# Kernel tuning notes

Hardware: AMD Instinct MI355X
Metric: run time of the kernel (lower is better)

## Reference

```python
"""Hybrid parallel-branch decoder trunk (2 layers).

Each layer:  x += W_out( sum_n sigmoid(G_n h) * (y_n P_n) ),  h = RMSNorm(x)
  with four causal token mixers y_n run in parallel on the same h, all fed by
  ONE combined input projection of h whose columns are partitioned among
  (A) chunked gMLP spatial gating, (B) DSA-style indexer-selected sparse attention,
  (C) chunkwise-parallel mLSTM, (D) gated short convolution, plus the branch gates;
  then x += W_down(relu(W_up RMSNorm(x))^2).
Input  x: (BATCH, SEQ, D_MODEL) float32; per-layer parameters are stacked on a
leading DEPTH axis.  Output: (BATCH, SEQ, D_MODEL).
"""
import jax, jax.numpy as jnp
from jax import lax
import numpy as np

D_MODEL = 1024
BATCH = 4
SEQ = 4096
DEPTH = 2

N_BRANCH = 4
BRANCH_W = 256
SGU_GROUPS = 4
SGU_GD = BRANCH_W // SGU_GROUPS
SGU_CHUNK = 128
ATT_HEADS = 4
ATT_HD = 64
IDX_HEADS = 8
IDX_HD = 64
TOPK_MAX = 256
QBLOCK = 128
ROPE_THETA = 10000.0
MLSTM_HEADS = 4
MLSTM_HD = 64
MLSTM_CHUNK = 128
CONV_WIDTH = 3
D_FF = 4 * D_MODEL
EPS = 1e-6

SPLIT_SIZES = (
    BRANCH_W, BRANCH_W,
    ATT_HEADS * ATT_HD, ATT_HEADS * ATT_HD, ATT_HEADS * ATT_HD,
    IDX_HEADS * IDX_HD, IDX_HD, IDX_HEADS,
    MLSTM_HEADS * MLSTM_HD, MLSTM_HEADS * MLSTM_HD, MLSTM_HEADS * MLSTM_HD, MLSTM_HEADS * MLSTM_HD,
    MLSTM_HEADS, MLSTM_HEADS,
    BRANCH_W, BRANCH_W, BRANCH_W,
    N_BRANCH * D_MODEL,
)
IN_W = sum(SPLIT_SIZES)


def rms_norm(x, g):
    xf = x.astype(jnp.float32)
    y = xf * lax.rsqrt(jnp.mean(xf * xf, axis=-1, keepdims=True) + EPS)
    return (y * g.astype(jnp.float32)).astype(x.dtype)


def layer_norm_nobias(x, g):
    xf = x.astype(jnp.float32)
    mu = jnp.mean(xf, axis=-1, keepdims=True)
    var = jnp.mean(jnp.square(xf - mu), axis=-1, keepdims=True)
    return ((xf - mu) * lax.rsqrt(var + EPS) * g.astype(jnp.float32)).astype(x.dtype)


def rotary(x, pos):
    d = x.shape[-1]
    half = d // 2
    inv = jnp.float32(ROPE_THETA) ** (-jnp.arange(half, dtype=jnp.float32) * 2.0 / d)
    ang = pos.astype(jnp.float32)[:, None] * inv[None, :]
    cos = jnp.cos(ang)[None, :, None, :]
    sin = jnp.sin(ang)[None, :, None, :]
    xf = x.astype(jnp.float32)
    x1, x2 = xf[..., :half], xf[..., half:]
    return jnp.concatenate([x1 * cos - x2 * sin, x2 * cos + x1 * sin], axis=-1).astype(x.dtype)


def sgu_mix(u, v, norm_g, w_s, b_s):
    bn, s, w = v.shape
    v = rms_norm(v, norm_g).reshape(bn, s // SGU_CHUNK, SGU_CHUNK, SGU_GROUPS, SGU_GD)
    mask = jnp.tril(jnp.ones((SGU_CHUNK, SGU_CHUNK), dtype=w_s.dtype))
    mixed = jnp.einsum('gts,bcsgd->bctgd', w_s * mask, v) + b_s.T[:, :, None]
    return u * mixed.reshape(bn, s, w)


def dsa_attention(q, k, v, q_idx, k_idx, w_idx):
    bn, s = q.shape[:2]
    n_sel = min(TOPK_MAX, s // 4)
    nb = s // QBLOCK
    kpos = jnp.arange(s)

    def to_blocks(a):
        return jnp.moveaxis(a.reshape((bn, nb, QBLOCK) + a.shape[2:]), 1, 0)

    def one_block(args):
        blk, qb, qib, wb = args
        tpos = blk * QBLOCK + jnp.arange(QBLOCK)
        rel = jax.nn.relu(jnp.einsum('bqhd,bsd->bqhs', qib, k_idx).astype(jnp.float32) * (IDX_HD ** -0.5))
        score = jnp.einsum('bqh,bqhs->bqs', wb.astype(jnp.float32) * (IDX_HEADS ** -0.5), rel)
        causal = kpos[None, :] <= tpos[:, None]
        score = jnp.where(causal[None], score, -jnp.inf)
        _, idx = lax.top_k(score, n_sel)
        valid = idx <= tpos[None, :, None]
        ks = jax.vmap(lambda a, i: a[i])(k, idx)
        vs = jax.vmap(lambda a, i: a[i])(v, idx)
        logits = jnp.einsum('bqhd,bqkhd->bhqk', qb, ks).astype(jnp.float32) * (ATT_HD ** -0.5)
        logits = jnp.where(valid[:, None], logits, -jnp.inf)
        p = jax.nn.softmax(logits, axis=-1).astype(vs.dtype)
        return jnp.einsum('bhqk,bqkhd->bqhd', p, vs)

    out = lax.map(one_block, (jnp.arange(nb), to_blocks(q), to_blocks(q_idx), to_blocks(w_idx)))
    return jnp.moveaxis(out, 0, 1).reshape(bn, s, -1)


def mlstm_chunkwise(q, k, v, i_pre, f_pre):
    bn, s, nh, d = q.shape
    nc = s // MLSTM_CHUNK
    L = MLSTM_CHUNK

    def chunks(a):
        a = a.astype(jnp.float32).reshape((bn, nc, L) + a.shape[2:])
        return jnp.moveaxis(a, (1, 3), (0, 2))

    xs = (chunks(q), chunks(k * (d ** -0.5)), chunks(v), chunks(i_pre), chunks(f_pre))
    tril = jnp.tril(jnp.ones((L, L), dtype=bool))

    def step(carry, inp):
        c_st, n_st, m_st = carry
        qc, kc, vc, ig, fg = inp
        b = jnp.cumsum(jax.nn.log_sigmoid(fg), axis=-1)
        dmat = jnp.where(tril, b[..., :, None] - b[..., None, :] + ig[..., None, :], -jnp.inf)
        inter = b + m_st[..., None]
        mj = jnp.maximum(inter, jnp.max(dmat, axis=-1))
        a = jnp.exp(dmat - mj[..., None]) * jnp.einsum('bhjd,bhsd->bhjs', qc, kc)
        w_inter = jnp.exp(inter - mj)
        num = w_inter[..., None] * jnp.einsum('bhjd,bhde->bhje', qc, c_st) + jnp.einsum('bhjs,bhse->bhje', a, vc)
        den = w_inter * jnp.einsum('bhjd,bhd->bhj', qc, n_st) + jnp.sum(a, axis=-1)
        h = num / jnp.maximum(jnp.abs(den), jnp.exp(-mj))[..., None]
        b_last = b[..., -1]
        m_new = mj[..., -1]
        wk = jnp.exp(b_last[..., None] - b + ig - m_new[..., None])
        decay = jnp.exp(b_last + m_st - m_new)
        c_new = decay[..., None, None] * c_st + jnp.einsum('bhs,bhsd,bhse->bhde', wk, kc, vc)
        n_new = decay[..., None] * n_st + jnp.einsum('bhs,bhsd->bhd', wk, kc)
        return (c_new, n_new, m_new), h

    init = (jnp.zeros((bn, nh, d, d), jnp.float32), jnp.zeros((bn, nh, d), jnp.float32),
            jnp.zeros((bn, nh), jnp.float32))
    _, hs = lax.scan(step, init, xs)
    return jnp.moveaxis(hs, (0, 2), (1, 3)).reshape(bn, s, nh, d)


def short_conv(b_gate, c_gate, x_in, w):
    z = c_gate * x_in
    y = lax.conv_general_dilated(z, w[:, None, :], window_strides=(1,), padding=[(CONV_WIDTH - 1, 0)],
                                 dimension_numbers=('NWC', 'WIO', 'NWC'), feature_group_count=z.shape[-1])
    return b_gate * y


def hybrid_mixer(h, pos, w_in, sgu_norm, sgu_w, sgu_b, q_norm, k_norm, kidx_norm,
                 i_bias, f_bias, mlstm_norm, conv_w, w_branch, w_out):
    bn, s, _ = h.shape
    proj = h @ w_in
    offsets = np.cumsum(SPLIT_SIZES)[:-1].tolist()
    (a_u, a_v, b_q, b_k, b_v, b_qi, b_ki, b_wi, c_q, c_k, c_v, c_o, c_i, c_f,
     d_b, d_c, d_x, g) = jnp.split(proj, offsets, axis=-1)

    def heads(a, nh):
        return a.reshape(bn, s, nh, -1)

    y_a = sgu_mix(jax.nn.gelu(a_u), jax.nn.gelu(a_v), sgu_norm, sgu_w, sgu_b)
    q = rotary(rms_norm(heads(b_q, ATT_HEADS), q_norm), pos)
    k = rotary(rms_norm(heads(b_k, ATT_HEADS), k_norm), pos)
    v = heads(b_v, ATT_HEADS)
    qi = rotary(heads(b_qi, IDX_HEADS), pos)
    ki = rotary(layer_norm_nobias(b_ki, kidx_norm)[:, :, None, :], pos)[:, :, 0, :]
    y_b = dsa_attention(q, k, v, qi, ki, b_wi)
    hc = mlstm_chunkwise(heads(c_q, MLSTM_HEADS), heads(c_k, MLSTM_HEADS), heads(c_v, MLSTM_HEADS),
                         c_i + i_bias, c_f + f_bias).astype(h.dtype)
    hc = rms_norm(hc, mlstm_norm.reshape(MLSTM_HEADS, MLSTM_HD)).reshape(bn, s, -1)
    y_c = jax.nn.sigmoid(c_o) * hc
    y_d = short_conv(d_b, d_c, d_x, conv_w)
    gates = jax.nn.sigmoid(g.reshape(bn, s, N_BRANCH, D_MODEL))
    merged = gates[:, :, 0] * (y_a @ w_branch[0])
    merged = merged + gates[:, :, 1] * (y_b @ w_branch[1])
    merged = merged + gates[:, :, 2] * (y_c @ w_branch[2])
    merged = merged + gates[:, :, 3] * (y_d @ w_branch[3])
    return merged @ w_out


def squared_relu_mlp(h, w_up, w_down):
    return jnp.square(jax.nn.relu(h @ w_up)) @ w_down


def setup_inputs(seed: int = 0) -> dict:
    key = jax.random.key(seed)
    ks = jax.random.split(key, 20)
    f32 = jnp.float32

    def nrm(k, shape, scale):
        return jax.random.normal(k, shape, f32) * scale

    def gain(k, shape):
        return 1.0 + 0.02 * jax.random.normal(k, shape, f32)

    f_bias = jnp.linspace(3.0, 6.0, MLSTM_HEADS, dtype=f32)[None, :] + 0.1 * jax.random.normal(ks[11], (DEPTH, MLSTM_HEADS), f32)
    return {
        "x": nrm(ks[0], (BATCH, SEQ, D_MODEL), 1.0),
        "ln_mix": gain(ks[1], (DEPTH, D_MODEL)),
        "w_in": nrm(ks[2], (DEPTH, D_MODEL, IN_W), D_MODEL ** -0.5),
        "sgu_norm": gain(ks[3], (DEPTH, BRANCH_W)),
        "sgu_w": nrm(ks[4], (DEPTH, SGU_GROUPS, SGU_CHUNK, SGU_CHUNK), SGU_CHUNK ** -0.5),
        "sgu_b": gain(ks[5], (DEPTH, SGU_GROUPS, SGU_CHUNK)),
        "q_norm": gain(ks[6], (DEPTH, ATT_HD)),
        "k_norm": gain(ks[7], (DEPTH, ATT_HD)),
        "kidx_norm": gain(ks[8], (DEPTH, IDX_HD)),
        "mlstm_i_bias": nrm(ks[10], (DEPTH, MLSTM_HEADS), 0.1),
        "mlstm_f_bias": f_bias,
        "mlstm_norm": gain(ks[12], (DEPTH, MLSTM_HEADS * MLSTM_HD)),
        "conv_w": nrm(ks[13], (DEPTH, CONV_WIDTH, BRANCH_W), CONV_WIDTH ** -0.5),
        "w_branch": nrm(ks[14], (DEPTH, N_BRANCH, BRANCH_W, D_MODEL), BRANCH_W ** -0.5),
        "w_out": nrm(ks[15], (DEPTH, D_MODEL, D_MODEL), D_MODEL ** -0.5),
        "ln_mlp": gain(ks[16], (DEPTH, D_MODEL)),
        "w_up": nrm(ks[17], (DEPTH, D_MODEL, D_FF), D_MODEL ** -0.5),
        "w_down": nrm(ks[18], (DEPTH, D_FF, D_MODEL), D_FF ** -0.5),
    }


def reference(x, ln_mix, w_in, sgu_norm, sgu_w, sgu_b, q_norm, k_norm, kidx_norm,
              mlstm_i_bias, mlstm_f_bias, mlstm_norm, conv_w, w_branch, w_out,
              ln_mlp, w_up, w_down):
    pos = jnp.arange(x.shape[1], dtype=jnp.int32)
    for l in range(DEPTH):
        h = rms_norm(x, ln_mix[l])
        x = x + hybrid_mixer(h, pos, w_in[l], sgu_norm[l], sgu_w[l], sgu_b[l], q_norm[l], k_norm[l],
                             kidx_norm[l], mlstm_i_bias[l], mlstm_f_bias[l], mlstm_norm[l],
                             conv_w[l], w_branch[l], w_out[l])
        h = rms_norm(x, ln_mlp[l])
        x = x + squared_relu_mlp(h, w_up[l], w_down[l])
    return x
```

## Files before the change

### kernel.hip

```cpp
#define MK_MULTI 0
#include <hip/hip_runtime.h>
#include <hip/hip_cooperative_groups.h>
#include <cstdio>
#include <cstdint>
namespace cg = cooperative_groups;

#define LAS __attribute__((address_space(3)))
typedef unsigned short bf16_t;
typedef short bf16x8 __attribute__((ext_vector_type(8)));
typedef float f32x4 __attribute__((ext_vector_type(4)));
typedef float f32x2 __attribute__((ext_vector_type(2)));
typedef unsigned u32x4 __attribute__((ext_vector_type(4)));
typedef unsigned u32x2 __attribute__((ext_vector_type(2)));

constexpr int D = 1024, NB = 4, S = 4096, M = NB * S, DEPTH = 2, FF = 4096, INW = 7760;
constexpr int O_AU = 0, O_AV = 256, O_BQ = 512, O_BK = 768, O_BV = 1024, O_QI = 1280, O_KI = 1792, O_WI = 1856,
              O_CQ = 1864, O_CK = 2120, O_CV = 2376, O_CO = 2632, O_CI = 2888, O_CF = 2892, O_DB = 2896, O_DC = 3152, O_DX = 3408, O_G = 3664;
constexpr int PW = 3840;
constexpr int P_AU = 0, P_AV = 256, P_Q = 512, P_K = 768, P_V = 1024, P_QI = 1280, P_CQ = 1792, P_CK = 2048, P_CV = 2304, P_CO = 2560,
              P_DB = 2816, P_DC = 3072, P_DX = 3328, P_KI = 3584;
constexpr float EPS = 1e-6f;
constexpr int NWAVES = 8, NT = 512;

constexpr size_t MiB = 1u << 20;
constexpr size_t WS_CTL = 0;
constexpr size_t WS_COS = 1 * MiB, WS_SIN = 1 * MiB + 512 * 1024;
constexpr size_t WS_MISC = 2 * MiB;
constexpr size_t WS_SSQA = 3 * MiB, WS_SSQB = 4 * MiB;
constexpr size_t WS_WIN = 5 * MiB;
constexpr size_t WS_WG = WS_WIN + (size_t)PW * D * 2;
constexpr size_t WS_WBR = WS_WG + (size_t)4096 * D * 2;
constexpr size_t WS_WOUT = WS_WBR + (size_t)4 * 1024 * 256 * 2;
constexpr size_t WS_XG = 25 * MiB;
constexpr size_t WS_BIG = 57 * MiB;
constexpr size_t WS_Y = 185 * MiB;
constexpr size_t WS_WUP = WS_Y, WS_WDN = WS_Y + 8 * MiB;
constexpr size_t WS_MG = 217 * MiB;
constexpr size_t WS_MASK = WS_MG, WS_STATE = WS_MG + 8 * MiB;
constexpr size_t WS_END = 249 * MiB;
constexpr int STATE_STRIDE = 4224;
static_assert(WS_WOUT + (size_t)D * D * 2 <= WS_XG && WS_STATE + (size_t)512 * STATE_STRIDE * 4 <= WS_END && WS_END <= 256 * MiB, "d_ws map");

constexpr int LDS_BYTES = 155648;

__device__ __forceinline__ float bf2f(bf16_t v) { return __uint_as_float((unsigned)v << 16); }
__device__ __forceinline__ unsigned f2bf(float f) { unsigned u = __float_as_uint(f); return (u + 0x7fffu + ((u >> 16) & 1u)) >> 16; }
__device__ __forceinline__ unsigned pk2(float lo, float hi) { return f2bf(lo) | (f2bf(hi) << 16); }
__device__ __forceinline__ unsigned cvt_pk_bf16(float lo, float hi) { unsigned r; asm volatile("v_cvt_pk_bf16_f32 %0, %1, %2" : "=v"(r) : "v"(lo), "v"(hi)); return r; }
__device__ __forceinline__ float lo_bf(unsigned w) { return __uint_as_float(w << 16); }
__device__ __forceinline__ float hi_bf(unsigned w) { return __uint_as_float(w & 0xffff0000u); }
__device__ __forceinline__ float wave_sum(float v) {
#pragma unroll
    for (int o = 1; o < 64; o <<= 1) v += __shfl_xor(v, o);
    return v;
}
__device__ __forceinline__ float wave_max(float v) {
#pragma unroll
    for (int o = 1; o < 64; o <<= 1) v = fmaxf(v, __shfl_xor(v, o));
    return v;
}
__device__ __forceinline__ int wave_sum_i(int v) {
#pragma unroll
    for (int o = 1; o < 64; o <<= 1) v += __shfl_xor(v, o);
    return v;
}
__device__ __forceinline__ float sigmoid_f(float x) { return __builtin_amdgcn_rcpf(1.f + __builtin_amdgcn_exp2f(-1.4426950408889634f * x)); }
__device__ __forceinline__ float gelu_tanh_f(float x) { const float u = 0.7978845608028654f * (x + 0.044715f * x * x * x); return x * __builtin_amdgcn_rcpf(1.f + __builtin_amdgcn_exp2f(-2.8853900817779268f * u)); }
__device__ __forceinline__ unsigned fkey(float s) { const unsigned u = __float_as_uint(s); return (u & 0x80000000u) ? ~u : (u | 0x80000000u); }

namespace pg8 {
constexpr int BM = 256, BK = 64, HALF = 128, HTB = HALF * BK * 2, STAGE_BYTES = 8 * HTB, NXCD = 8, WGM = 8;
__host__ __device__ __forceinline__ int lds_byte(int r, int c) { const int st = (r >> 4) * 2 + (c >> 5), rr = r & 15, cc = c & 31, ob = rr * 64 + cc * 2; return st * 1024 + (ob ^ (((ob >> 9) & 1) << 5)); }
__host__ __device__ __forceinline__ void stage_rc(int b, int& R, int& C) { const int st = b / 1024, sb = b % 1024, swz = sb ^ (((sb >> 9) & 1) << 5); R = (st >> 1) * 16 + swz / 64; C = (st & 1) * 32 + (swz % 64) / 2; }
__host__ __device__ __forceinline__ int perm32(int rho) { const int n = rho >> 4, i = rho & 15; return 8 * (i >> 2) + 4 * n + (i & 3); }

struct Unit { int pm, pn, z; };
template <int K_, int LDA_, int LDB_, unsigned APM_, unsigned AZ_, unsigned BPN_, unsigned BZ_> struct Gemm {
    const bf16_t* A; const bf16_t* Bt;
    static constexpr int K = K_, lda = LDA_, ldb = LDB_; static constexpr unsigned aPm = APM_, aZ = AZ_, bPn = BPN_, bZ = BZ_;
};
template <class G> __device__ __forceinline__ const char* pa(const G& g, const Unit& u) { return (const char*)g.A + (size_t)((unsigned)u.pm * G::aPm + (unsigned)u.z * G::aZ); }
template <class G> __device__ __forceinline__ const char* pb(const G& g, const Unit& u) { return (const char*)g.Bt + (size_t)((unsigned)u.pn * G::bPn + (unsigned)u.z * G::bZ); }

struct StaticOrder {
    int nM, nN, nwg, G, c;
    __host__ __device__ void init(int M_, int N_, int G_, int c_) { nM = M_ / BM; nN = N_ / BM; nwg = nM * nN; G = G_; c = c_; }
    __host__ __device__ bool next(int i, Unit& u) const {
        const long L = (long)i * G + c; if (L >= nwg) return false;
        int wgid = (int)L; { const int q = nwg / NXCD, r = nwg % NXCD, xcd = wgid % NXCD, off = wgid / NXCD; wgid = (xcd < r ? xcd * (q + 1) : r * (q + 1) + (xcd - r) * q) + off; }
        const int nig = WGM * nN, gid = wgid / nig, fm = gid * WGM, gsz = (nM - fm) < WGM ? (nM - fm) : WGM;
        u.pm = fm + ((wgid % nig) % gsz); u.pn = (wgid % nig) / gsz; u.z = 0; return true;
    }
};
template <int MODE> struct SuperOrder {
    StaticOrder so;
    __host__ __device__ void init(int G_, int c_) { so.init(M, 1024, G_, c_); }
    __host__ __device__ bool next(int i, Unit& u) const {
        Unit b; if (!so.next(i >> 2, b)) return false;
        const int sub = i & 3; u.pm = b.pm; if (MODE == 0) { u.pn = b.pn; u.z = sub; } else { u.pn = 4 * b.pn + sub; u.z = 0; } return true;
    }
};

template <class Epi, class Sched, bool ALIGN_EPI, class GemmT>
__device__ __forceinline__ void gemm_phase(LAS unsigned char* lds, const GemmT g, const Sched& S, const Epi& E, const int tid) {
    const int wid = __builtin_amdgcn_readfirstlane(tid >> 6), lane = tid & 63, wr = wid >> 2, wc = wid & 3, fr = lane & 15, fq = lane >> 4;
    constexpr int K = GemmT::K, nt = K / BK;
    unsigned voffA[2], voffB[2];
#pragma unroll
    for (int i = 0; i < 2; ++i) { int R, C; stage_rc(tid * 16 + i * 8192, R, C); const int Rb = Epi::PERM ? ((R & ~31) + perm32(R & 31)) : R;
        voffA[i] = (unsigned)(R * GemmT::lda + C) * 2u; voffB[i] = (unsigned)(Rb * GemmT::ldb + C) * 2u; }
    const size_t kstep = (size_t)(BK * 2);
    constexpr size_t hA = (size_t)HALF * GemmT::lda * 2, hB = (size_t)HALF * GemmT::ldb * 2;
    const unsigned ldsw = (unsigned)wid * 1024u;
    const int aoff = lds_byte(wr * 64 + fr, fq * 8), boff = lds_byte(wc * 32 + fr, fq * 8);
#define PG8_SA(b, h) (((b) * 2 + (h)) * HTB)
#define PG8_SB(b, h) ((4 + (b) * 2 + (h)) * HTB)
#define PG8_STAGE(bufoff, gbase, voff) do { _Pragma("unroll") for (int _i = 0; _i < 2; ++_i) \
        __builtin_amdgcn_global_load_lds((const unsigned*)((const char*)(gbase) + (voff)[_i]), (LAS unsigned*)(lds + (bufoff) + ldsw + _i * 8192), 16, 0, 0); } while (0)
#define PG8_LDA(dst, b, h) do { _Pragma("unroll") for (int m = 0; m < 4; ++m) _Pragma("unroll") for (int k = 0; k < 2; ++k) dst[m][k] = *(const LAS bf16x8*)(lds + PG8_SA(b, h) + aoff + m * 2048 + k * 1024); } while (0)
#define PG8_LDB(dst, b, h) do { _Pragma("unroll") for (int n = 0; n < 2; ++n) _Pragma("unroll") for (int k = 0; k < 2; ++k) dst[n][k] = *(const LAS bf16x8*)(lds + PG8_SB(b, h) + boff + n * 2048 + k * 1024); } while (0)
#define PG8_MMA(ai, bj, At, Bt) do { __builtin_amdgcn_s_setprio(1); _Pragma("unroll") for (int m = 0; m < 4; ++m) _Pragma("unroll") for (int n = 0; n < 2; ++n) _Pragma("unroll") for (int k = 0; k < 2; ++k) \
        acc[ai][bj][m][n] = __builtin_amdgcn_mfma_f32_16x16x32_bf16(Bt[n][k], At[m][k], acc[ai][bj][m][n], 0, 0, 0); __builtin_amdgcn_s_setprio(0); } while (0)
#define PG8_WAIT_V(n) asm volatile("s_waitcnt vmcnt(" #n ")" ::: "memory")
#define PG8_WAIT_L(n) asm volatile("s_waitcnt lgkmcnt(" #n ")" ::: "memory")
#define PG8_BAR __builtin_amdgcn_s_barrier()
#define PG8_SCHED __builtin_amdgcn_sched_barrier(0)
    Unit cur, nxt; int ui = 0;
    if (!S.next(0, cur)) return;
    f32x4 acc[2][2][4][2];
#pragma unroll
    for (int a = 0; a < 2; ++a)
#pragma unroll
        for (int b = 0; b < 2; ++b)
#pragma unroll
            for (int m = 0; m < 4; ++m)
#pragma unroll
                for (int n = 0; n < 2; ++n) acc[a][b][m][n] = (f32x4){0.f, 0.f, 0.f, 0.f};
    bf16x8 At[4][2], B0[2][2], B1[2][2];
    const char* cA = pa(g, cur); const char* cB = pb(g, cur);
    PG8_STAGE(PG8_SB(0, 0), cB, voffB); PG8_STAGE(PG8_SB(0, 1), cB + hB, voffB); PG8_STAGE(PG8_SA(0, 0), cA, voffA); PG8_STAGE(PG8_SA(0, 1), cA + hA, voffA);
    if (wr == 1) PG8_BAR;
    PG8_WAIT_V(2); PG8_BAR;
    PG8_STAGE(PG8_SB(1, 0), cB + kstep, voffB); PG8_STAGE(PG8_SA(1, 0), cA + kstep, voffA); PG8_STAGE(PG8_SB(1, 1), cB + hB + kstep, voffB);
    PG8_WAIT_V(6); PG8_BAR;
    for (;;) {
        const bool has_next = S.next(ui + 1, nxt);
        const char* nA = has_next ? pa(g, nxt) : cA; const char* nB = has_next ? pb(g, nxt) : cB;
#pragma unroll 1
        for (int t = 0; t < nt; t += 2) {
            const bool last = (t == nt - 2);
            const char* a1 = cA + (size_t)(t + 1) * kstep;
            const char* a2 = last ? nA : cA + (size_t)(t + 2) * kstep; const char* b2 = last ? nB : cB + (size_t)(t + 2) * kstep;
            const char* a3 = a2 + kstep; const char* b3 = b2 + kstep;
            PG8_LDB(B0, 0, 0); PG8_LDB(B1, 0, 1); PG8_SCHED; PG8_LDA(At, 0, 0); PG8_STAGE(PG8_SA(1, 1), a1 + hA, voffA);
            PG8_WAIT_V(8); PG8_WAIT_L(0); PG8_BAR; PG8_MMA(0, 0, At, B0); PG8_MMA(0, 1, At, B1); PG8_BAR; PG8_SCHED;
            PG8_LDA(At, 0, 1); PG8_STAGE(PG8_SB(0, 0), b2, voffB); PG8_STAGE(PG8_SB(0, 1), b2 + hB, voffB); PG8_STAGE(PG8_SA(0, 0), a2, voffA);
            PG8_WAIT_V(8); PG8_WAIT_L(0); PG8_BAR; PG8_MMA(1, 0, At, B0); PG8_MMA(1, 1, At, B1); PG8_BAR; PG8_SCHED;
            PG8_LDB(B0, 1, 0); PG8_LDB(B1, 1, 1); PG8_SCHED; PG8_LDA(At, 1, 0); PG8_STAGE(PG8_SA(0, 1), a2 + hA, voffA);
            PG8_WAIT_V(8); PG8_WAIT_L(0); PG8_BAR; PG8_MMA(0, 0, At, B0); PG8_MMA(0, 1, At, B1); PG8_BAR; PG8_SCHED;
            PG8_LDA(At, 1, 1); PG8_STAGE(PG8_SB(1, 0), b3, voffB); PG8_STAGE(PG8_SB(1, 1), b3 + hB, voffB); PG8_STAGE(PG8_SA(1, 0), a3, voffA);
            PG8_WAIT_V(8); PG8_WAIT_L(0); PG8_BAR; PG8_MMA(1, 0, At, B0); PG8_MMA(1, 1, At, B1); PG8_BAR; PG8_SCHED;
        }
        if constexpr (ALIGN_EPI) { if (wr == 0) PG8_BAR; }
        { int fr2 = fr, fq2 = fq; asm volatile("" : "+v"(fr2), "+v"(fq2)); E(acc, cur, wr, wc, fr2, fq2); }
        if (!has_next) break;
#pragma unroll
        for (int a = 0; a < 2; ++a)
#pragma unroll
            for (int b = 0; b < 2; ++b)
#pragma unroll
                for (int m = 0; m < 4; ++m)
#pragma unroll
                    for (int n = 0; n < 2; ++n) acc[a][b][m][n] = (f32x4){0.f, 0.f, 0.f, 0.f};
        cur = nxt; cA = nA; cB = nB; ++ui;
        if constexpr (ALIGN_EPI) { if (wr == 1) PG8_BAR; }
    }
    PG8_WAIT_V(0);
    if constexpr (!ALIGN_EPI) { if (wr == 0) PG8_BAR; }
    PG8_BAR;
#undef PG8_SA
#undef PG8_SB
#undef PG8_STAGE
#undef PG8_LDA
#undef PG8_LDB
#undef PG8_MMA
#undef PG8_WAIT_V
#undef PG8_WAIT_L
#undef PG8_BAR
#undef PG8_SCHED
}
}
namespace epi {
using pg8::Unit;
typedef f32x4 Acc[2][2][4][2];

__device__ __forceinline__ float row_scale(const float* ssq, int row) {
    const f32x4* sp = (const f32x4*)(ssq + (size_t)row * 16);
    const f32x4 a = sp[0], b = sp[1], c = sp[2], d = sp[3];
    const float t = ((a[0] + a[1]) + (a[2] + a[3])) + ((b[0] + b[1]) + (b[2] + b[3])) + ((c[0] + c[1]) + (c[2] + c[3])) + ((d[0] + d[1]) + (d[2] + d[3]));
    return rsqrtf(t * (1.0f / 1024.0f) + EPS);
}
__device__ __forceinline__ u32x4 pack8(const f32x4 a, const f32x4 b) { u32x4 w; w.x = cvt_pk_bf16(a[0], a[1]); w.y = cvt_pk_bf16(a[2], a[3]); w.z = cvt_pk_bf16(b[0], b[1]); w.w = cvt_pk_bf16(b[2], b[3]); return w; }

struct EpiProj {
    static constexpr bool PERM = true;
    bf16_t* P; float* misc; const float* ssq; const float* cs; const float* sn; const float* gt;     bf16_t* VT;     bf16_t* KI;     bf16_t* CVT;     float* ssqv;
    __device__ __forceinline__ void operator()(const Acc& acc, const Unit& u, int wr, int wc, int fr, int fq) const {
        const int T = u.pn; const int row0 = u.pm * 256 + wr * 64 + fr;
        if (T == 2 || T == 3 || T == 5 || T == 6 || T == 14) {
            if (T == 14 && wc >= 2) return;
            if (T == 14 && wc == 1) {
                if (fq < 2) {
#pragma unroll
                    for (int ai = 0; ai < 2; ++ai)
#pragma unroll
                        for (int m = 0; m < 4; ++m) { const int row = row0 + ai * 128 + m * 16; const float rs = row_scale(ssq, row);
                            float* mp = misc + (size_t)row * 16 + 8 * fq; *(f32x4*)mp = acc[ai][0][m][0] * rs; *(f32x4*)(mp + 4) = acc[ai][0][m][1] * rs; }
                }
                return;
            }
            const int mode = (T == 14) ? 2 : (T <= 3 ? 1 : 0);
            const float* gp = gt + 64 * ((T == 2) ? 0 : (T == 3) ? 1 : 2);
            f32x4 g1[2], g2[2];
#pragma unroll
            for (int n = 0; n < 2; ++n) { if (mode) { g1[n] = *(const f32x4*)(gp + 8 * fq + 4 * n); g2[n] = *(const f32x4*)(gp + 32 + 8 * fq + 4 * n); } else { g1[n] = (f32x4){1.f, 1.f, 1.f, 1.f}; g2[n] = g1[n]; } }
#pragma unroll
            for (int ai = 0; ai < 2; ++ai)
#pragma unroll
                for (int m = 0; m < 4; ++m) {
                    const int row = row0 + ai * 128 + m * 16; const float rs = row_scale(ssq, row); const int pos = row & (S - 1);
                    f32x4 x1[2], x2[2];
#pragma unroll
                    for (int n = 0; n < 2; ++n) { x1[n] = acc[ai][0][m][n] * rs; x2[n] = acc[ai][1][m][n] * rs; }
                    if (mode == 2) {
                        float s = 0.f;
#pragma unroll
                        for (int n = 0; n < 2; ++n) s += (x1[n][0] + x1[n][1]) + (x1[n][2] + x1[n][3]) + (x2[n][0] + x2[n][1]) + (x2[n][2] + x2[n][3]);
                        s += __shfl_xor(s, 16); s += __shfl_xor(s, 32); const float mu = s * (1.f / 64.f);
#pragma unroll
                        for (int n = 0; n < 2; ++n) { x1[n] = x1[n] - mu; x2[n] = x2[n] - mu; }
                    }
                    if (mode) {
                        float q = 0.f;
#pragma unroll
                        for (int n = 0; n < 2; ++n) { const f32x4 a = x1[n] * x1[n], b = x2[n] * x2[n]; q += (a[0] + a[1]) + (a[2] + a[3]) + (b[0] + b[1]) + (b[2] + b[3]); }
                        q += __shfl_xor(q, 16); q += __shfl_xor(q, 32); const float rr = rsqrtf(q * (1.f / 64.f) + EPS);
#pragma unroll
                        for (int n = 0; n < 2; ++n) { x1[n] = x1[n] * rr * g1[n]; x2[n] = x2[n] * rr * g2[n]; }
                    }
                    f32x4 o1[2], o2[2];
#pragma unroll
                    for (int n = 0; n < 2; ++n) { const f32x4 c = *(const f32x4*)(cs + (size_t)pos * 32 + 8 * fq + 4 * n), s = *(const f32x4*)(sn + (size_t)pos * 32 + 8 * fq + 4 * n);
                        o1[n] = x1[n] * c - x2[n] * s; o2[n] = x2[n] * c + x1[n] * s; }
                    bf16_t* op = P + (size_t)row * PW + 256 * T + 64 * wc + 8 * fq;
                    *(u32x4*)op = pack8(o1[0], o1[1]); *(u32x4*)(op + 32) = pack8(o2[0], o2[1]);
                    if (T == 14) { bf16_t* kp = KI + (size_t)row * 64 + 8 * fq; *(u32x4*)kp = pack8(o1[0], o1[1]); *(u32x4*)(kp + 32) = pack8(o2[0], o2[1]); }
                }
            return;
        }
        const int act = (T <= 1) ? 1 : 0; const float sc = (T == 8) ? 0.125f : 1.0f;
#pragma unroll
        for (int ai = 0; ai < 2; ++ai)
#pragma unroll
            for (int m = 0; m < 4; ++m) {
                const int row = row0 + ai * 128 + m * 16; const float rs = row_scale(ssq, row) * sc;
                bf16_t* op = P + (size_t)row * PW + 256 * T + 32 * wc + 8 * fq; float qv = 0.f;
#pragma unroll
                for (int bj = 0; bj < 2; ++bj) { f32x4 v0 = acc[ai][bj][m][0] * rs, v1 = acc[ai][bj][m][1] * rs;
                    if (act) {
#pragma unroll
                        for (int e = 0; e < 4; ++e) { v0[e] = gelu_tanh_f(v0[e]); v1[e] = gelu_tanh_f(v1[e]); }
                        const f32x4 a2 = v0 * v0, b2 = v1 * v1; qv += ((a2[0] + a2[1]) + (a2[2] + a2[3])) + ((b2[0] + b2[1]) + (b2[2] + b2[3])); }
                    *(u32x4*)(op + bj * 128) = pack8(v0, v1);
                    if (T == 4 || T == 9) { bf16_t* vp = (T == 4 ? VT : CVT) + ((size_t)((row >> 12) * 256 + bj * 128 + 32 * wc + 8 * fq)) * S + (row & (S - 1));
#pragma unroll
                        for (int e = 0; e < 4; ++e) { vp[(size_t)e * S] = (bf16_t)f2bf(v0[e]); vp[(size_t)(4 + e) * S] = (bf16_t)f2bf(v1[e]); } } }
                if (T == 1) { qv += __shfl_xor(qv, 16); qv += __shfl_xor(qv, 32); if (fq == 0) ssqv[(size_t)row * 4 + wc] = qv; }
            }
    }
};

struct EpiPlain {
    static constexpr bool PERM = true;
    bf16_t* O; int ldc; int zcols;
    __device__ __forceinline__ void operator()(const Acc& acc, const Unit& u, int wr, int wc, int fr, int fq) const {
        const int row0 = u.pm * 256 + wr * 64 + fr; const int col0 = u.z * zcols + u.pn * 256 + 32 * wc + 8 * fq;
#pragma unroll
        for (int ai = 0; ai < 2; ++ai)
#pragma unroll
            for (int m = 0; m < 4; ++m) { bf16_t* op = O + (size_t)(row0 + ai * 128 + m * 16) * ldc + col0;
#pragma unroll
                for (int bj = 0; bj < 2; ++bj) *(u32x4*)(op + bj * 128) = pack8(acc[ai][bj][m][0], acc[ai][bj][m][1]); }
    }
};

struct EpiGate {
    static constexpr bool PERM = true;
    bf16_t* MG; const bf16_t* BR; const float* ssq;
    __device__ __forceinline__ void operator()(const Acc& acc, const Unit& u, int wr, int wc, int fr, int fq) const {
        const int row0 = u.pm * 256 + wr * 64 + fr; const int ch0 = u.pn * 64 + 16 * wc + 4 * fq;
#pragma unroll
        for (int ai = 0; ai < 2; ++ai)
#pragma unroll
            for (int m = 0; m < 4; ++m) {
                const int row = row0 + ai * 128 + m * 16; const float rs = row_scale(ssq, row);
                const bf16_t* bp = BR + (size_t)row * 4096 + ch0; f32x4 o = (f32x4){0.f, 0.f, 0.f, 0.f};
#pragma unroll
                for (int bj = 0; bj < 2; ++bj)
#pragma unroll
                    for (int n = 0; n < 2; ++n) { const u32x2 w = *(const u32x2*)(bp + (2 * bj + n) * 1024); const f32x4 a = acc[ai][bj][m][n] * rs;
                        o[0] += sigmoid_f(a[0]) * lo_bf(w.x); o[1] += sigmoid_f(a[1]) * hi_bf(w.x); o[2] += sigmoid_f(a[2]) * lo_bf(w.y); o[3] += sigmoid_f(a[3]) * hi_bf(w.y); }
                u32x2 ow; ow.x = cvt_pk_bf16(o[0], o[1]); ow.y = cvt_pk_bf16(o[2], o[3]);
                *(u32x2*)(MG + (size_t)row * 1024 + ch0) = ow;
            }
    }
};

struct EpiResid {
    static constexpr bool PERM = true;
    const float* res; float* out; bf16_t* XG; const float* gain; float* ssq;
    __device__ __forceinline__ void operator()(const Acc& acc, const Unit& u, int wr, int wc, int fr, int fq) const {
        const int row0 = u.pm * 256 + wr * 64 + fr; const int col0 = u.pn * 256 + 32 * wc + 8 * fq;
        f32x4 gv[2][2];
#pragma unroll
        for (int bj = 0; bj < 2; ++bj)
#pragma unroll
            for (int n = 0; n < 2; ++n) gv[bj][n] = gain ? *(const f32x4*)(gain + col0 + bj * 128 + 4 * n) : (f32x4){1.f, 1.f, 1.f, 1.f};
#pragma unroll
        for (int ai = 0; ai < 2; ++ai)
#pragma unroll
            for (int m = 0; m < 4; ++m) {
                const int row = row0 + ai * 128 + m * 16; const size_t off = (size_t)row * 1024 + col0; float q = 0.f;
#pragma unroll
                for (int bj = 0; bj < 2; ++bj) {
                    const f32x4 r0 = *(const f32x4*)(res + off + bj * 128), r1 = *(const f32x4*)(res + off + bj * 128 + 4);
                    const f32x4 x0 = r0 + acc[ai][bj][m][0], x1 = r1 + acc[ai][bj][m][1];
                    *(f32x4*)(out + off + bj * 128) = x0; *(f32x4*)(out + off + bj * 128 + 4) = x1;
                    const f32x4 a = x0 * x0, b = x1 * x1; q += ((a[0] + a[1]) + (a[2] + a[3])) + ((b[0] + b[1]) + (b[2] + b[3]));
                    *(u32x4*)(XG + off + bj * 128) = pack8(x0 * gv[bj][0], x1 * gv[bj][1]);
                }
                q += __shfl_xor(q, 16); q += __shfl_xor(q, 32);
                if (fq == 0) ssq[(size_t)row * 16 + 4 * u.pn + wc] = q;
            }
    }
};

struct EpiUp {
    static constexpr bool PERM = true;
    bf16_t* H; const float* ssq;
    __device__ __forceinline__ void operator()(const Acc& acc, const Unit& u, int wr, int wc, int fr, int fq) const {
        const int row0 = u.pm * 256 + wr * 64 + fr; const int col0 = u.pn * 256 + 32 * wc + 8 * fq;
#pragma unroll
        for (int ai = 0; ai < 2; ++ai)
#pragma unroll
            for (int m = 0; m < 4; ++m) { const int row = row0 + ai * 128 + m * 16; const float rs = row_scale(ssq, row); bf16_t* op = H + (size_t)row * FF + col0;
#pragma unroll
                for (int bj = 0; bj < 2; ++bj) { f32x4 v0 = acc[ai][bj][m][0] * rs, v1 = acc[ai][bj][m][1] * rs;
#pragma unroll
                    for (int e = 0; e < 4; ++e) { v0[e] = fmaxf(v0[e], 0.f); v1[e] = fmaxf(v1[e], 0.f); }
                    *(u32x4*)(op + bj * 128) = pack8(v0 * v0, v1 * v1); } }
    }
};
}
struct Args {
    const float* in[18]; float* out; unsigned char* ws; int ph_lo, ph_hi; int coop, pad;
};
struct Frame { LAS unsigned char* lds; int tid, lane, wave, G, vcu; };
constexpr int PTR_OFF = LDS_BYTES - 512;
enum { I_X = 0, I_LN_MIX, I_W_IN, I_SGU_NORM, I_SGU_W, I_SGU_B, I_Q_NORM, I_K_NORM, I_KIDX_NORM, I_I_BIAS, I_F_BIAS, I_MNORM, I_CONV_W, I_W_BRANCH, I_W_OUT, I_LN_MLP, I_W_UP, I_W_DOWN, I_OUT, I_WS };
__device__ __forceinline__ unsigned char* ptr_at(const Frame& F, int i) { const LAS unsigned* p = (const LAS unsigned*)(F.lds + PTR_OFF) + 2 * i;
    const unsigned lo = __builtin_amdgcn_readfirstlane(p[0]), hi = __builtin_amdgcn_readfirstlane(p[1]);
    typedef __attribute__((address_space(1))) unsigned char* gptr_t;
    return (unsigned char*)(gptr_t)(((unsigned long long)hi << 32) | lo); }
#define INP(i) ((const float*)ptr_at(F, (i)))
#define WSP(off) (ptr_at(F, I_WS) + (off))
constexpr size_t WS_GT = 512 * 1024;
__device__ __forceinline__ size_t maskt_idx(int m, int w) { const int b = m >> 12, t = m & (S - 1); return ((size_t)(b * 64 + (w >> 1)) * S + t) * 2 + (w & 1); }


#define XB_TMO      128
#define XB_XCNT(j)  (256  + 64 * (j))
#define XB_XSUB(j)  (1280 + 64 * (j))
#define XB_XGEN(j)  (2304 + 64 * (j))
#define XB_TOP      3328
#define XB_TOPGEN   3392
#define XCD_BAR_WORDS 3456
#define XB_SPIN_CAP (1u << 22)
constexpr size_t WS_BAR = 64 * 1024;
constexpr size_t CTL_ZERO_BYTES = 128 * 1024;
__device__ __forceinline__ unsigned xb_ld(unsigned* p)              { return __hip_atomic_load(p, __ATOMIC_RELAXED, __HIP_MEMORY_SCOPE_AGENT); }
__device__ __forceinline__ unsigned xb_add(unsigned* p, unsigned v) { return __hip_atomic_fetch_add(p, v, __ATOMIC_RELAXED, __HIP_MEMORY_SCOPE_AGENT); }
__device__ __forceinline__ unsigned xb_xcc_id() { return (unsigned)__builtin_amdgcn_s_getreg((3 << 11) | 20) & 0xFu; }
#define XB_SPIN(cond, bar) do { unsigned _sp = 0; while (cond) { __builtin_amdgcn_s_sleep(1); \
    if ((++_sp & 255u) == 0u) { if (xb_ld(&(bar)[XB_TMO])) break; if (_sp > XB_SPIN_CAP) { atomicAdd(&(bar)[XB_TMO], 1u); break; } } } } while (0)
struct XcdBarrier { unsigned* bar; unsigned x; volatile LAS unsigned* st; };
__device__ __forceinline__ XcdBarrier xcd_barrier_post(unsigned* bar, volatile LAS unsigned* st) {
    XcdBarrier b; b.bar = bar; b.x = xb_xcc_id(); b.st = st;
    if (threadIdx.x == 0) (void)xb_add(&bar[XB_XCNT(b.x)], 1u);
    return b;
}
__device__ __forceinline__ void xcd_barrier_complete(unsigned* bar, unsigned x, unsigned& nloc, unsigned& nx) {
    const unsigned G = gridDim.x * gridDim.y * gridDim.z;
    unsigned sum, cnt, mine, sp = 0u;
    for (;;) {
        sum = 0u; cnt = 0u; mine = 0u;
#pragma unroll
        for (unsigned j = 0; j < 16; ++j) { const unsigned c = xb_ld(&bar[XB_XCNT(j)]); sum += c; cnt += (c > 0u) ? 1u : 0u; mine = (j == x) ? c : mine; }
        if (sum == G) break;
        __builtin_amdgcn_s_sleep(1);
        if ((++sp & 255u) == 0u) { if (xb_ld(&bar[XB_TMO])) break; if (sp > XB_SPIN_CAP) { atomicAdd(&bar[XB_TMO], 1u); break; } }
    }
    nloc = mine > 0u ? mine : 1u; nx = cnt > 0u ? cnt : 1u;
}
__device__ __forceinline__ void xcd_barrier(const XcdBarrier& b) {
    asm volatile("s_waitcnt vmcnt(0)" ::: "memory");
    __syncthreads();
    if (threadIdx.x == 0) {
        unsigned* bar = b.bar;
        __builtin_amdgcn_s_waitcnt(0);
        unsigned nloc = b.st[0], nx = b.st[1];
        if (nloc == 0u) { xcd_barrier_complete(bar, b.x, nloc, nx); b.st[0] = nloc; b.st[1] = nx; }
        const unsigned old = xb_add(&bar[XB_XSUB(b.x)], 1u);
        const unsigned gen = old / nloc;
        if (old + 1u == (gen + 1u) * nloc) {
            __builtin_amdgcn_fence(__ATOMIC_RELEASE, "agent");
            asm volatile("s_waitcnt vmcnt(0)" ::: "memory");
            const unsigned og = xb_add(&bar[XB_TOP], 1u);
            const unsigned tg = og / nx;
            if (og + 1u == (tg + 1u) * nx) xb_add(&bar[XB_TOPGEN], 1u);
            else XB_SPIN(xb_ld(&bar[XB_TOPGEN]) == tg, bar);
            __builtin_amdgcn_fence(__ATOMIC_ACQUIRE, "agent");
            xb_add(&bar[XB_XGEN(b.x)], 1u);
            asm volatile("s_waitcnt vmcnt(0)" ::: "memory");
        } else {
            XB_SPIN(xb_ld(&bar[XB_XGEN(b.x)]) == gen, bar);
            __builtin_amdgcn_fence(__ATOMIC_ACQUIRE, "agent");
            asm volatile("s_waitcnt vmcnt(0)" ::: "memory");
        }
    }
    __syncthreads();
}

__device__ __forceinline__ int win_src(int p) {
    const int T = p >> 8, q = p & 255, bj = q >> 7, wc = (q >> 5) & 3, j = q & 31, hd = 64 * wc + 32 * bj + j;
    switch (T) {
        case 0: return O_AU + q; case 1: return O_AV + q; case 2: return O_BQ + hd; case 3: return O_BK + hd; case 4: return O_BV + q;
        case 5: return O_QI + hd; case 6: return O_QI + 256 + hd; case 7: return O_CQ + q; case 8: return O_CK + q; case 9: return O_CV + q;
        case 10: return O_CO + q; case 11: return O_DB + q; case 12: return O_DC + q; case 13: return O_DX + q;
        default: break;
    }
    if (wc == 0) return O_KI + 32 * bj + j;
    if (wc == 1 && bj == 0 && j < 16) return j < 8 ? O_WI + j : (j < 12 ? O_CI + (j - 8) : O_CF + (j - 12));
    return -1;
}
__device__ __forceinline__ int wg_src(int p) {
    const int pn = p >> 8, q = p & 255, bj = q >> 7, wc = (q >> 5) & 3, fq = (q >> 3) & 3, n = (q >> 2) & 1, e = q & 3;
    return O_G + (2 * bj + n) * 1024 + 64 * pn + 16 * wc + 4 * fq + e;
}
template <int MAP>
__device__ __forceinline__ void conv_item(const float* W, int K, int srcN, bf16_t* WT, LAS float* scr, int item, int nrows, int lane) {
    const int nblk = nrows / 32, kb = item / nblk, nb = item % nblk, k0 = 64 * kb, n0 = 32 * nb;
    const int nn = n0 + (lane & 31); const int src = MAP == 0 ? nn : (MAP == 1 ? win_src(nn) : wg_src(nn));
    float wv_[32]; const float* wp_ = W + (size_t)(k0 + (lane >> 5)) * srcN + (src >= 0 ? src : 0);
#pragma unroll
    for (int i = 0; i < 32; ++i) wv_[i] = __builtin_nontemporal_load(wp_ + (size_t)(2 * i) * srcN);
#pragma unroll
    for (int i = 0; i < 32; ++i) scr[(2 * i + (lane >> 5)) * 33 + (lane & 31)] = src >= 0 ? wv_[i] : 0.f;
    asm volatile("s_waitcnt lgkmcnt(0)" ::: "memory");
    const int c = lane & 7;
#pragma unroll
    for (int j = 0; j < 4; ++j) { const int n = (lane >> 3) + 8 * j; const LAS float* s = scr + (8 * c) * 33 + n;
        u32x4 o; o.x = pk2(s[0 * 33], s[1 * 33]); o.y = pk2(s[2 * 33], s[3 * 33]); o.z = pk2(s[4 * 33], s[5 * 33]); o.w = pk2(s[6 * 33], s[7 * 33]);
        *(u32x4*)(WT + (size_t)(n0 + n) * K + k0 + 8 * c) = o; }
    asm volatile("s_waitcnt lgkmcnt(0)" ::: "memory");
}
__device__ __forceinline__ void convert_mix_weights(Frame& F, int l) {

    LAS float* scr = (LAS float*)(F.lds + F.wave * 16384);
    const int gw = F.vcu * NWAVES + F.wave, NGW = F.G * NWAVES;
    constexpr int I_WIN = (D / 64) * (PW / 32), I_WG = (D / 64) * (4096 / 32), I_BR = (256 / 64) * (1024 / 32), I_OUT = (D / 64) * (D / 32);
    constexpr int NIT = I_WIN + I_WG + 4 * I_BR + I_OUT;
    const float* win = INP(I_W_IN) + (size_t)l * D * INW;
    for (int it = gw; it < NIT; it += NGW) {
        int r = it;
        if (r < I_WIN) { conv_item<1>(win, D, INW, ((bf16_t*)WSP(WS_WIN)), scr, r, PW, F.lane); continue; } r -= I_WIN;
        if (r < I_WG) { conv_item<2>(win, D, INW, ((bf16_t*)WSP(WS_WG)), scr, r, 4096, F.lane); continue; } r -= I_WG;
        if (r < 4 * I_BR) { const int nb = r / I_BR; conv_item<0>(INP(I_W_BRANCH) + ((size_t)l * 4 + nb) * 256 * D, 256, D, ((bf16_t*)WSP(WS_WBR)) + (size_t)nb * 1024 * 256, scr, r % I_BR, 1024, F.lane); continue; } r -= 4 * I_BR;
        conv_item<0>(INP(I_W_OUT) + (size_t)l * D * D, D, D, ((bf16_t*)WSP(WS_WOUT)), scr, r, D, F.lane);
    }
}
__device__ __forceinline__ void convert_mlp_weights(Frame& F, int l) {

    LAS float* scr = (LAS float*)(F.lds + F.wave * 16384);
    const int gw = F.vcu * NWAVES + F.wave, NGW = F.G * NWAVES;
    constexpr int I_UP = (D / 64) * (FF / 32), I_DN = (FF / 64) * (D / 32);
    for (int it = gw; it < I_UP + I_DN; it += NGW) {
        if (it < I_UP) conv_item<0>(INP(I_W_UP) + (size_t)l * D * FF, D, FF, ((bf16_t*)WSP(WS_WUP)), scr, it, FF, F.lane);
        else conv_item<0>(INP(I_W_DOWN) + (size_t)l * FF * D, FF, D, ((bf16_t*)WSP(WS_WDN)), scr, it - I_UP, D, F.lane);
    }
}
__device__ __forceinline__ void prologue_rows(Frame& F) {
    float* COS = (float*)WSP(WS_COS); float* SIN = (float*)WSP(WS_SIN); float* SSQA = (float*)WSP(WS_SSQA); bf16_t* XG = (bf16_t*)WSP(WS_XG); const float* x = INP(I_X); const float* ln_mix = INP(I_LN_MIX);
    const int gt = F.vcu * NT + F.tid, NGT = F.G * NT;
    for (int i = gt; i < S * 32; i += NGT) { const int pos = i >> 5, k = i & 31; const float inv = powf(10000.f, -(float)k * 2.0f / 64.f); const float ang = (float)pos * inv; COS[i] = cosf(ang); SIN[i] = sinf(ang); }
    const int gw = F.vcu * NWAVES + F.wave, NGW = F.G * NWAVES;
    for (int m = gw; m < M; m += NGW) {
        const f32x4* xr = (const f32x4*)(x + (size_t)m * D) + F.lane; const f32x4* gr = (const f32x4*)ln_mix + F.lane;
        unsigned long long* o8 = (unsigned long long*)(XG + (size_t)m * D) + F.lane;
#pragma unroll
        for (int j = 0; j < 4; ++j) { const f32x4 v = xr[64 * j], g = gr[64 * j]; float s = (v[0] * v[0] + v[1] * v[1]) + (v[2] * v[2] + v[3] * v[3]);
            s += __shfl_xor(s, 1); s += __shfl_xor(s, 2); s += __shfl_xor(s, 4); s += __shfl_xor(s, 8);
            if ((F.lane & 15) == 0) SSQA[(size_t)m * 16 + 4 * j + (F.lane >> 4)] = s;
            o8[64 * j] = (unsigned long long)pk2(v[0] * g[0], v[1] * g[1]) | ((unsigned long long)pk2(v[2] * g[2], v[3] * g[3]) << 32); }
    }
}

__device__ __forceinline__ void sgu_simple(Frame& F, int l) {
    bf16_t* PROJ = (bf16_t*)WSP(WS_BIG); bf16_t* Y = (bf16_t*)WSP(WS_Y); const float* sgu_norm = INP(I_SGU_NORM); const float* sgu_w = INP(I_SGU_W); const float* sgu_b = INP(I_SGU_B);
    LAS float* r_s = (LAS float*)F.lds; LAS float* vn = r_s + 128;
    const float* gain = sgu_norm + l * 256; const float* sw = sgu_w + (size_t)l * 4 * 128 * 128; const float* sb = sgu_b + l * 4 * 128;
    for (int item = F.vcu; item < 512; item += F.G) {
        const int g = item & 3, m0 = (item >> 2) * 128;
        for (int i = 0; i < 16; ++i) { const int tok = F.wave * 16 + i; const u32x2 w = *(const u32x2*)(PROJ + (size_t)(m0 + tok) * PW + P_AV + 4 * F.lane);
            const float a = lo_bf(w.x), b = hi_bf(w.x), c = lo_bf(w.y), d = hi_bf(w.y); const float ss = wave_sum((a * a + b * b) + (c * c + d * d));
            if (F.lane == 0) r_s[tok] = rsqrtf(ss * (1.f / 256.f) + EPS); }
        __syncthreads();
        for (int idx = F.tid; idx < 8192; idx += NT) { const int s = idx >> 6, d = idx & 63; vn[idx] = bf2f(PROJ[(size_t)(m0 + s) * PW + P_AV + g * 64 + d]) * r_s[s] * gain[g * 64 + d]; }
        __syncthreads();
        const int d = F.tid & 63, tq = F.tid >> 6;
        for (int tl = tq; tl < 128; tl += 8) { const float* w = sw + ((size_t)g * 128 + tl) * 128; float acc = 0.f;
            for (int s = 0; s <= tl; ++s) acc = fmaf(w[s], vn[s * 64 + d], acc);
            acc += sb[g * 128 + tl];
            Y[(size_t)(m0 + tl) * D + g * 64 + d] = (bf16_t)f2bf(bf2f(PROJ[(size_t)(m0 + tl) * PW + P_AU + g * 64 + d]) * acc); }
        __syncthreads();
    }
}
__device__ __forceinline__ void conv_simple(Frame& F, int l) {
    bf16_t* PROJ = (bf16_t*)WSP(WS_BIG); bf16_t* Y = (bf16_t*)WSP(WS_Y); const float* conv_w = INP(I_CONV_W);
    const float* cw = conv_w + l * 3 * 256;
    for (int i = F.vcu * NT + F.tid; i < M * 256; i += F.G * NT) { const int m = i >> 8, c = i & 255, t = m & (S - 1); float acc = 0.f;
#pragma unroll
        for (int j = 0; j < 3; ++j) { const int tt = t - 2 + j; if (tt >= 0) { const size_t r = (size_t)(m - 2 + j) * PW; acc = fmaf(cw[j * 256 + c], bf2f(PROJ[r + P_DC + c]) * bf2f(PROJ[r + P_DX + c]), acc); } }
        Y[(size_t)m * D + 768 + c] = (bf16_t)f2bf(bf2f(PROJ[(size_t)m * PW + P_DB + c]) * acc); }
}
__device__ __forceinline__ void indexer_simple(Frame& F) {
    float* MISC = (float*)WSP(WS_MISC); unsigned* MASK = (unsigned*)WSP(WS_MASK); bf16_t* PROJ = (bf16_t*)WSP(WS_BIG);
    LAS float* sc = (LAS float*)F.lds; LAS int* red = (LAS int*)(sc + 4096); LAS unsigned* msk = (LAS unsigned*)(red + 16);
    for (int m = F.vcu; m < M; m += F.G) {
        const int t = m & (S - 1), b0 = m - t, n = t + 1;
        if (n <= 256) { if (F.tid < 128) { const int lo = 32 * F.tid; MASK[maskt_idx(m, F.tid)] = (lo + 32 <= n) ? 0xffffffffu : (lo >= n ? 0u : ((1u << (n - lo)) - 1u)); } continue; }
        float qreg[8], wh[8];
#pragma unroll
        for (int h = 0; h < 8; ++h) { qreg[h] = bf2f(PROJ[(size_t)m * PW + P_QI + h * 64 + F.lane]); wh[h] = MISC[(size_t)m * 16 + h] * 0.35355339059327373f; }
        for (int s0 = 0; s0 < n; s0 += NT) {
            const int s = s0 + F.tid, sc_ = s < n ? s : n - 1; const u32x4* kr = (const u32x4*)(PROJ + (size_t)(b0 + sc_) * PW + P_KI);
            float kf[64];
#pragma unroll
            for (int i = 0; i < 8; ++i) { const u32x4 w = kr[i]; kf[8 * i] = lo_bf(w.x); kf[8 * i + 1] = hi_bf(w.x); kf[8 * i + 2] = lo_bf(w.y); kf[8 * i + 3] = hi_bf(w.y); kf[8 * i + 4] = lo_bf(w.z); kf[8 * i + 5] = hi_bf(w.z); kf[8 * i + 6] = lo_bf(w.w); kf[8 * i + 7] = hi_bf(w.w); }
            float acc = 0.f;
#pragma unroll
            for (int h = 0; h < 8; ++h) { float d0 = 0.f, d1 = 0.f;
#pragma unroll
                for (int e = 0; e < 64; e += 2) { d0 = fmaf(__builtin_bit_cast(float, __builtin_amdgcn_readlane(__builtin_bit_cast(int, qreg[h]), e)), kf[e], d0);
                                                   d1 = fmaf(__builtin_bit_cast(float, __builtin_amdgcn_readlane(__builtin_bit_cast(int, qreg[h]), e + 1)), kf[e + 1], d1); }
                acc += wh[h] * fmaxf((d0 + d1) * 0.125f, 0.f); }
            if (s < n) sc[s] = acc;
        }
        __syncthreads();
        unsigned Tk = 0u;
        for (int bit = 31; bit >= 0; --bit) {
            const unsigned cand = Tk | (1u << bit); int c = 0;
            for (int s = F.tid; s < n; s += NT) c += (fkey(sc[s]) >= cand) ? 1 : 0;
            c = wave_sum_i(c); if (F.lane == 0) red[F.wave] = c; __syncthreads();
            int tot = 0;
#pragma unroll
            for (int w = 0; w < 8; ++w) tot += red[w];
            __syncthreads();
            if (tot >= 256) Tk = cand;
        }
        int cg_ = 0, ce = 0;
        for (int s = F.tid; s < n; s += NT) { const unsigned k = fkey(sc[s]); cg_ += k > Tk ? 1 : 0; ce += k == Tk ? 1 : 0; }
        cg_ = wave_sum_i(cg_); ce = wave_sum_i(ce); if (F.lane == 0) { red[F.wave] = cg_; red[8 + F.wave] = ce; }
        if (F.tid < 128) msk[F.tid] = 0u;
        __syncthreads();
        int ngt = 0, neq = 0;
#pragma unroll
        for (int w = 0; w < 8; ++w) { ngt += red[w]; neq += red[8 + w]; }
        const bool all_eq = (ngt + neq == 256);
        for (int s = F.tid; s < n; s += NT) { const unsigned k = fkey(sc[s]); if (k > Tk || (all_eq && k == Tk)) atomicOr((unsigned*)&msk[s >> 5], 1u << (s & 31)); }
        __syncthreads();
        if (!all_eq && F.tid == 0) { int need = 256 - ngt; for (int s = 0; s < n && need > 0; ++s) if (fkey(sc[s]) == Tk) { msk[s >> 5] |= 1u << (s & 31); --need; } }
        __syncthreads();
        if (F.tid < 128) MASK[maskt_idx(m, F.tid)] = msk[F.tid];
        __syncthreads();
    }
}
__device__ __forceinline__ void attn_simple(Frame& F) {
    unsigned* MASK = (unsigned*)WSP(WS_MASK); bf16_t* PROJ = (bf16_t*)WSP(WS_BIG); bf16_t* Y = (bf16_t*)WSP(WS_Y);
    LAS unsigned* msk = (LAS unsigned*)F.lds; LAS int* sel = (LAS int*)(msk + 128); LAS float* lg = (LAS float*)(sel + 256); LAS int* nsel = (LAS int*)(lg + 4 * 256);
    for (int m = F.vcu; m < M; m += F.G) {
        const int t = m & (S - 1), b0 = m - t;
        if (F.tid < 128) msk[F.tid] = MASK[maskt_idx(m, F.tid)];
        __syncthreads();
        if (F.tid == 0) { int c = 0; for (int w = 0; w < 128; ++w) { unsigned bits = msk[w]; while (bits) { const int i = __builtin_ctz(bits); if (c < 256) sel[c] = 32 * w + i; ++c; bits &= bits - 1; } } nsel[0] = c < 256 ? c : 256; }
        __syncthreads();
        const int ns = nsel[0], h = F.wave & 3, part = F.wave >> 2;
        const float q = bf2f(PROJ[(size_t)m * PW + P_Q + h * 64 + F.lane]);
        for (int j = part; j < ns; j += 2) { const float d = wave_sum(q * bf2f(PROJ[(size_t)(b0 + sel[j]) * PW + P_K + h * 64 + F.lane])); if (F.lane == 0) lg[h * 256 + j] = d * 0.125f; }
        __syncthreads();
        if (F.wave < 4) {
            float mx = -INFINITY; for (int j = F.lane; j < ns; j += 64) mx = fmaxf(mx, lg[h * 256 + j]); mx = wave_max(mx);
            float sm = 0.f; for (int j = F.lane; j < ns; j += 64) sm += __expf(lg[h * 256 + j] - mx); sm = wave_sum(sm);
            float o = 0.f; for (int j = 0; j < ns; ++j) o = fmaf(__expf(lg[h * 256 + j] - mx), bf2f(PROJ[(size_t)(b0 + sel[j]) * PW + P_V + h * 64 + F.lane]), o);
            Y[(size_t)m * D + 256 + h * 64 + F.lane] = (bf16_t)f2bf(o / sm);
        }
        __syncthreads();
    }
}
__device__ __forceinline__ void mlstm1_simple(Frame& F, int l) {
    float* MISC = (float*)WSP(WS_MISC); float* STATE = (float*)WSP(WS_STATE); bf16_t* PROJ = (bf16_t*)WSP(WS_BIG); const float* i_bias = INP(I_I_BIAS); const float* f_bias = INP(I_F_BIAS);
    LAS float* bs = (LAS float*)F.lds; LAS float* ig = bs + 128; LAS float* wk = ig + 128; LAS float* kt = wk + 128; LAS float* vt = kt + 128 * 64;
    for (int item = F.vcu; item < 512; item += F.G) {
        const int bh = item >> 5, c = item & 31, b = bh >> 2, h = bh & 3, m0 = b * S + c * 128;
        if (F.tid < 128) { const float f = MISC[(size_t)(m0 + F.tid) * 16 + 12 + h] + f_bias[l * 4 + h]; bs[F.tid] = fminf(f, 0.f) - log1pf(__expf(-fabsf(f))); ig[F.tid] = MISC[(size_t)(m0 + F.tid) * 16 + 8 + h] + i_bias[l * 4 + h]; }
        for (int idx = F.tid; idx < 8192; idx += NT) { const int s = idx >> 6, d = idx & 63; kt[idx] = bf2f(PROJ[(size_t)(m0 + s) * PW + P_CK + h * 64 + d]); vt[idx] = bf2f(PROJ[(size_t)(m0 + s) * PW + P_CV + h * 64 + d]); }
        __syncthreads();
        if (F.tid == 0) { float a = 0.f; for (int s = 0; s < 128; ++s) { a += bs[s]; bs[s] = a; } }
        __syncthreads();
        const float B = bs[127];
        if (F.tid < 128) wk[F.tid] = __expf(B - bs[F.tid] + ig[F.tid]);
        __syncthreads();
        const int e = F.tid & 63, dq = F.tid >> 6; float acc[8];
#pragma unroll
        for (int i = 0; i < 8; ++i) acc[i] = 0.f;
        for (int s = 0; s < 128; ++s) { const float kv = wk[s] * vt[s * 64 + e];
#pragma unroll
            for (int i = 0; i < 8; ++i) acc[i] = fmaf(kt[s * 64 + dq * 8 + i], kv, acc[i]); }
        float* st = STATE + (size_t)item * STATE_STRIDE;
#pragma unroll
        for (int i = 0; i < 8; ++i) st[e * 64 + dq * 8 + i] = acc[i];
        if (F.tid < 64) { float a = 0.f; for (int s = 0; s < 128; ++s) a = fmaf(wk[s], kt[s * 64 + F.tid], a); st[4096 + F.tid] = a; }
        if (F.tid == 0) st[4160] = B;
        __syncthreads();
    }
}
__device__ __forceinline__ void mlstm2_simple(Frame& F, int l) {
    float* MISC = (float*)WSP(WS_MISC); float* STATE = (float*)WSP(WS_STATE); bf16_t* PROJ = (bf16_t*)WSP(WS_BIG); bf16_t* Y = (bf16_t*)WSP(WS_Y); const float* i_bias = INP(I_I_BIAS); const float* f_bias = INP(I_F_BIAS); const float* mnorm = INP(I_MNORM);
    LAS float* Cs = (LAS float*)F.lds; LAS float* ns = Cs + 4096; LAS float* bs = ns + 64; LAS float* ig = bs + 128; LAS float* A = ig + 128;
    LAS float* qt = A + 128 * 128; LAS float* kt = qt + 128 * 65;
    for (int item = F.vcu; item < 512; item += F.G) {
        const int bh = item >> 5, c = item & 31, b = bh >> 2, h = bh & 3, m0 = b * S + c * 128;
        { float Cv[8]; float nv = 0.f;
#pragma unroll
          for (int k = 0; k < 8; ++k) Cv[k] = 0.f;
          for (int cc = 0; cc < c; ++cc) { const float* st = STATE + (size_t)(bh * 32 + cc) * STATE_STRIDE; const float dec = __expf(st[4160]);
#pragma unroll
              for (int k = 0; k < 8; ++k) Cv[k] = fmaf(dec, Cv[k], st[F.tid + NT * k]);
              if (F.tid < 64) nv = fmaf(dec, nv, st[4096 + F.tid]); }
#pragma unroll
          for (int k = 0; k < 8; ++k) Cs[F.tid + NT * k] = Cv[k];
          if (F.tid < 64) ns[F.tid] = nv; }
        if (F.tid < 128) { const float f = MISC[(size_t)(m0 + F.tid) * 16 + 12 + h] + f_bias[l * 4 + h]; bs[F.tid] = fminf(f, 0.f) - log1pf(__expf(-fabsf(f))); ig[F.tid] = MISC[(size_t)(m0 + F.tid) * 16 + 8 + h] + i_bias[l * 4 + h]; }
        for (int idx = F.tid; idx < 8192; idx += NT) { const int s = idx >> 6, d = idx & 63; qt[s * 65 + d] = bf2f(PROJ[(size_t)(m0 + s) * PW + P_CQ + h * 64 + d]); kt[s * 65 + d] = bf2f(PROJ[(size_t)(m0 + s) * PW + P_CK + h * 64 + d]); }
        __syncthreads();
        if (F.tid == 0) { float a = 0.f; for (int s = 0; s < 128; ++s) { a += bs[s]; bs[s] = a; } }
        __syncthreads();
        { const int s = F.tid & 127, jq = F.tid >> 7;
          for (int j = jq; j < 128; j += 4) { float v = 0.f;
              if (s <= j) { float d = 0.f;
#pragma unroll 16
                  for (int k = 0; k < 64; ++k) d = fmaf(qt[j * 65 + k], kt[s * 65 + k], d);
                  v = __expf(bs[j] - bs[s] + ig[s]) * d; }
              A[j * 128 + s] = v; } }
        __syncthreads();
        LAS float* vt = kt;
        for (int idx = F.tid; idx < 8192; idx += NT) { const int s = idx >> 6, d = idx & 63; vt[idx] = bf2f(PROJ[(size_t)(m0 + s) * PW + P_CV + h * 64 + d]); }
        __syncthreads();
        const int e = F.lane; const float gn = mnorm[l * 256 + h * 64 + e];
        for (int j = F.wave; j < 128; j += 8) {
            float num = 0.f, qn = 0.f, sa = 0.f;
            for (int d = 0; d < 64; ++d) { const float qd = qt[j * 65 + d]; num = fmaf(qd, Cs[d * 64 + e], num); qn = fmaf(qd, ns[d], qn); }
            const float eb = __expf(bs[j]); num *= eb; qn *= eb;
            for (int s = 0; s <= j; ++s) { const float a = A[j * 128 + s]; num = fmaf(a, vt[s * 64 + e], num); sa += a; }
            const float hv = num / fmaxf(fabsf(qn + sa), 1.f);
            const float r = rsqrtf(wave_sum(hv * hv) * (1.f / 64.f) + EPS);
            const size_t row = (size_t)(m0 + j);
            Y[row * D + 512 + h * 64 + e] = (bf16_t)f2bf(sigmoid_f(bf2f(PROJ[row * PW + P_CO + h * 64 + e])) * hv * r * gn);
        }
        __syncthreads();
    }
}
typedef float f32x16 __attribute__((ext_vector_type(16)));
constexpr size_t WS_VT = WS_BIG + 120 * MiB;
constexpr float LOG2E = 1.4426950408889634f;

__device__ __forceinline__ void attn_mfma(Frame& F, int l) {
    const unsigned long long* MASKT = (const unsigned long long*)WSP(WS_MASK); const bf16_t* PROJ = (const bf16_t*)WSP(WS_BIG); const bf16_t* VT = (const bf16_t*)WSP(WS_VT);
    bf16_t* Y = (bf16_t*)WSP(WS_Y); const float* gt = (const float*)WSP(WS_GT) + l * 192;
    const int lane = F.lane, r32 = lane & 31, hi = lane >> 5, grp = F.wave >> 2, w4 = F.wave & 3, lg = F.tid & 255;
    const float mq = wave_max(fabsf(gt[lane])), mk = wave_max(fabsf(gt[64 + lane]));
    const float c1 = 0.125f * LOG2E, c2 = 8.f * mq * mk * 1.01f * LOG2E;
    constexpr int ROWB = 144, TILEB = 64 * ROWB;
    LAS unsigned char* gb = F.lds + grp * 4 * TILEB;
    LAS float* comb = (LAS float*)(F.lds + 8 * TILEB);
    const int srow0 = lg >> 3, sc0 = lg & 7;
    for (int item = F.vcu; item < 256; item += F.G) {
        const int bh = item >> 4, sidx = item & 15, b = bh >> 2, h = bh & 3;
#pragma unroll 1
        for (int half = 0; half < 2; ++half) {
            const int qb = half == 0 ? sidx : 31 - sidx, q0 = qb * 128, ntl = qb + 1;
            const int qrow = b * S + q0 + w4 * 32 + r32, tq = q0 + w4 * 32 + r32;
            bf16x8 qf[4];
#pragma unroll
            for (int s = 0; s < 4; ++s) qf[s] = *(const bf16x8*)(PROJ + (size_t)qrow * PW + P_Q + h * 64 + 16 * s + 8 * hi);
            f32x16 o0, o1;
#pragma unroll
            for (int r = 0; r < 16; ++r) { o0[r] = 0.f; o1[r] = 0.f; }
            float lsum = 0.f;
            const bf16_t* kbase = PROJ + (size_t)(b * S + srow0) * PW + P_K + h * 64 + sc0 * 8;
            const bf16_t* vbase = VT + (size_t)(b * 256 + h * 64 + srow0) * S + sc0 * 8;
            const unsigned long long* mbase = MASKT + (size_t)(b * 64) * S + tq;
            u32x4 kr0, kr1, vr0, vr1; unsigned long long mw, mwn = 0ull;
            { const int t = grp; kr0 = *(const u32x4*)(kbase + (size_t)t * 64 * PW); kr1 = *(const u32x4*)(kbase + (size_t)(t * 64 + 32) * PW);
              vr0 = *(const u32x4*)(vbase + t * 64); vr1 = *(const u32x4*)(vbase + 32 * S + t * 64); mw = mbase[(size_t)t * S];
              LAS unsigned char* kb = gb; LAS unsigned char* vb = gb + TILEB;
              *(LAS u32x4*)(kb + srow0 * ROWB + sc0 * 16) = kr0; *(LAS u32x4*)(kb + (srow0 + 32) * ROWB + sc0 * 16) = kr1;
              *(LAS u32x4*)(vb + srow0 * ROWB + sc0 * 16) = vr0; *(LAS u32x4*)(vb + (srow0 + 32) * ROWB + sc0 * 16) = vr1; }
            __syncthreads();
#pragma unroll 1
            for (int i = 0; i < ntl; ++i) {
                const int cur = i & 1; const bool more = (i + 1 < ntl);
                if (more) { const int t = 2 * (i + 1) + grp; kr0 = *(const u32x4*)(kbase + (size_t)t * 64 * PW); kr1 = *(const u32x4*)(kbase + (size_t)(t * 64 + 32) * PW);
                    vr0 = *(const u32x4*)(vbase + t * 64); vr1 = *(const u32x4*)(vbase + 32 * S + t * 64); mwn = mbase[(size_t)t * S]; }
                const LAS unsigned char* kb = gb + cur * 2 * TILEB; const LAS unsigned char* vb = kb + TILEB;
                f32x16 p0, p1;
#pragma unroll
                for (int r = 0; r < 16; ++r) { p0[r] = 0.f; p1[r] = 0.f; }
#pragma unroll
                for (int s = 0; s < 4; ++s) {
                    const bf16x8 k0 = *(const LAS bf16x8*)(kb + r32 * ROWB + 32 * s + 16 * hi), k1 = *(const LAS bf16x8*)(kb + (32 + r32) * ROWB + 32 * s + 16 * hi);
                    p0 = __builtin_amdgcn_mfma_f32_32x32x16_bf16(k0, qf[s], p0, 0, 0, 0); p1 = __builtin_amdgcn_mfma_f32_32x32x16_bf16(k1, qf[s], p1, 0, 0, 0);
                }
                const unsigned sh0 = (unsigned)mw >> (4 * hi), sh1 = (unsigned)(mw >> 32) >> (4 * hi);
#pragma unroll
                for (int r = 0; r < 16; ++r) { const int cb = (r & 3) + 8 * (r >> 2);
                    const float e0 = __builtin_amdgcn_exp2f(p0[r] * c1 - c2), e1 = __builtin_amdgcn_exp2f(p1[r] * c1 - c2);
                    p0[r] = ((sh0 >> cb) & 1u) ? e0 : 0.f; p1[r] = ((sh1 >> cb) & 1u) ? e1 : 0.f; lsum += p0[r] + p1[r]; }
#pragma unroll
                for (int ks = 0; ks < 4; ++ks) {
                    u32x4 pw;
                    if (ks < 2) { pw.x = cvt_pk_bf16(p0[8 * ks + 0], p0[8 * ks + 1]); pw.y = cvt_pk_bf16(p0[8 * ks + 2], p0[8 * ks + 3]); pw.z = cvt_pk_bf16(p0[8 * ks + 4], p0[8 * ks + 5]); pw.w = cvt_pk_bf16(p0[8 * ks + 6], p0[8 * ks + 7]); }
                    else { const int k2 = ks - 2; pw.x = cvt_pk_bf16(p1[8 * k2 + 0], p1[8 * k2 + 1]); pw.y = cvt_pk_bf16(p1[8 * k2 + 2], p1[8 * k2 + 3]); pw.z = cvt_pk_bf16(p1[8 * k2 + 4], p1[8 * k2 + 5]); pw.w = cvt_pk_bf16(p1[8 * k2 + 6], p1[8 * k2 + 7]); }
                    const bf16x8 pf = __builtin_bit_cast(bf16x8, pw);
                    const int vo = 64 * (ks >> 1) + 32 * (ks & 1) + 8 * hi;
                    const u32x2 a0 = *(const LAS u32x2*)(vb + r32 * ROWB + vo), a1 = *(const LAS u32x2*)(vb + r32 * ROWB + vo + 16);
                    const u32x2 b0 = *(const LAS u32x2*)(vb + (32 + r32) * ROWB + vo), b1 = *(const LAS u32x2*)(vb + (32 + r32) * ROWB + vo + 16);
                    const u32x4 va = {a0.x, a0.y, a1.x, a1.y}, vb4 = {b0.x, b0.y, b1.x, b1.y};
                    o0 = __builtin_amdgcn_mfma_f32_32x32x16_bf16(__builtin_bit_cast(bf16x8, va), pf, o0, 0, 0, 0);
                    o1 = __builtin_amdgcn_mfma_f32_32x32x16_bf16(__builtin_bit_cast(bf16x8, vb4), pf, o1, 0, 0, 0);
                }
                if (more) { LAS unsigned char* kn = gb + (cur ^ 1) * 2 * TILEB; LAS unsigned char* vn = kn + TILEB;
                    *(LAS u32x4*)(kn + srow0 * ROWB + sc0 * 16) = kr0; *(LAS u32x4*)(kn + (srow0 + 32) * ROWB + sc0 * 16) = kr1;
                    *(LAS u32x4*)(vn + srow0 * ROWB + sc0 * 16) = vr0; *(LAS u32x4*)(vn + (srow0 + 32) * ROWB + sc0 * 16) = vr1; mw = mwn; }
                __syncthreads();
            }
            if (grp == 1) { LAS float* cw = comb + w4 * 33 * 64 + lane;
#pragma unroll
                for (int r = 0; r < 16; ++r) { cw[r * 64] = o0[r]; cw[(16 + r) * 64] = o1[r]; }
                cw[32 * 64] = lsum; }
            __syncthreads();
            if (grp == 0) { const LAS float* cw = comb + w4 * 33 * 64 + lane;
#pragma unroll
                for (int r = 0; r < 16; ++r) { o0[r] += cw[r * 64]; o1[r] += cw[(16 + r) * 64]; }
                lsum += cw[32 * 64]; lsum += __shfl_xor(lsum, 32); const float inv = 1.f / lsum;
                bf16_t* yp = Y + (size_t)qrow * D + 256 + h * 64 + 4 * hi;
#pragma unroll
                for (int g4 = 0; g4 < 4; ++g4) { u32x2 w0, w1;
                    w0.x = cvt_pk_bf16(o0[4 * g4] * inv, o0[4 * g4 + 1] * inv); w0.y = cvt_pk_bf16(o0[4 * g4 + 2] * inv, o0[4 * g4 + 3] * inv);
                    w1.x = cvt_pk_bf16(o1[4 * g4] * inv, o1[4 * g4 + 1] * inv); w1.y = cvt_pk_bf16(o1[4 * g4 + 2] * inv, o1[4 * g4 + 3] * inv);
                    *(u32x2*)(yp + 8 * g4) = w0; *(u32x2*)(yp + 32 + 8 * g4) = w1; } }
            __syncthreads();
        }
    }
}

constexpr size_t WS_KI = 234 * MiB;
template <int J, unsigned MSK>
__device__ __forceinline__ void tr_stage(unsigned (&a)[32]) {
#pragma unroll
    for (int k = 0; k < 32; ++k) if ((k & J) == 0) { const unsigned t = (a[k] ^ (a[k + J] >> J)) & MSK; a[k] ^= t; a[k + J] ^= (t << J); }
}
__device__ __forceinline__ void transpose32(unsigned (&a)[32]) {
    tr_stage<16, 0x0000FFFFu>(a); tr_stage<8, 0x00FF00FFu>(a); tr_stage<4, 0x0F0F0F0Fu>(a); tr_stage<2, 0x33333333u>(a); tr_stage<1, 0x55555555u>(a);
}
__device__ __forceinline__ int wave_total_i(int v) {
    v += __builtin_amdgcn_update_dpp(0, v, 0x111, 0xf, 0xf, false);
    v += __builtin_amdgcn_update_dpp(0, v, 0x112, 0xf, 0xf, false);
    v += __builtin_amdgcn_update_dpp(0, v, 0x114, 0xf, 0xf, false);
    v += __builtin_amdgcn_update_dpp(0, v, 0x118, 0xf, 0xf, false);
    v += __builtin_amdgcn_update_dpp(0, v, 0x142, 0xa, 0xf, false);
    v += __builtin_amdgcn_update_dpp(0, v, 0x143, 0xc, 0xf, false);
    return __builtin_amdgcn_readlane(v, 63);
}
__device__ __forceinline__ void indexer_mfma(Frame& F) {
    const float* MISC = (const float*)WSP(WS_MISC); unsigned long long* MASKT = (unsigned long long*)WSP(WS_MASK); const bf16_t* PROJ = (const bf16_t*)WSP(WS_BIG); const bf16_t* KI = (const bf16_t*)WSP(WS_KI);
    LAS float* sc = (LAS float*)F.lds;
    const int lane = F.lane, r32 = lane & 31, hi = lane >> 5, wv = F.wave;
    for (int pi = F.vcu; pi < 1024; pi += F.G) {
        const int b = pi >> 8, pp = pi & 255;
#pragma unroll 1
        for (int half = 0; half < 2; ++half) {
            const int t0 = 8 * (half == 0 ? pp : 511 - pp), m0 = b * S + t0, tq = t0 + wv;
            unsigned long long myword = 0ull;
            if (t0 + 8 <= 256) {
                const int lo = 64 * lane; myword = (tq >= lo + 63) ? ~0ull : (tq < lo ? 0ull : ((2ull << (tq - lo)) - 1ull));
                MASKT[(size_t)(b * 64 + lane) * S + tq] = myword;
                continue;
            }
            const int nmax = t0 + 8, ntile = (nmax + 31) >> 5;
            bf16x8 qa[2][4]; float wq[2][4][4];
#pragma unroll
            for (int i = 0; i < 2; ++i) {
                const bf16_t* qp = PROJ + (size_t)(m0 + 4 * i + (r32 >> 3)) * PW + P_QI + (r32 & 7) * 64 + 8 * hi;
#pragma unroll
                for (int s = 0; s < 4; ++s) qa[i][s] = *(const bf16x8*)(qp + 16 * s);
#pragma unroll
                for (int qq = 0; qq < 4; ++qq) { const f32x4 w4 = *(const f32x4*)(MISC + (size_t)(m0 + 4 * i + qq) * 16 + 4 * hi);
#pragma unroll
                    for (int e = 0; e < 4; ++e) wq[i][qq][e] = w4[e] * (0.125f * 0.35355339059327373f); }
            }
            bf16x8 kring[4][4];
#define IDX_LOADK(u_, j_) do { const int key_ = 32 * (j_) + r32; const int krow_ = key_ < nmax ? key_ : nmax - 1; const bf16_t* kp_ = KI + (size_t)(b * S + krow_) * 64 + 8 * hi; \
    _Pragma("unroll") for (int s_ = 0; s_ < 4; ++s_) kring[u_][s_] = *(const bf16x8*)(kp_ + 16 * s_); } while (0)
#pragma unroll
            for (int u = 0; u < 4; ++u) IDX_LOADK(u, wv + 8 * u);
            for (int jb = wv; jb < ntile; jb += 32) {
#pragma unroll
                for (int u = 0; u < 4; ++u) {
                    const int j = jb + 8 * u;
                    if (j < ntile) {
                        const int key = 32 * j + r32;
                        bf16x8 kb[4];
#pragma unroll
                        for (int s = 0; s < 4; ++s) kb[s] = kring[u][s];
                        IDX_LOADK(u, j + 32);
#pragma unroll
                        for (int i = 0; i < 2; ++i) {
                            f32x16 d;
#pragma unroll
                            for (int r = 0; r < 16; ++r) d[r] = 0.f;
#pragma unroll
                            for (int s = 0; s < 4; ++s) d = __builtin_amdgcn_mfma_f32_32x32x16_bf16(qa[i][s], kb[s], d, 0, 0, 0);
                            float part[4];
#pragma unroll
                            for (int qq = 0; qq < 4; ++qq) { float a = 0.f;
#pragma unroll
                                for (int e = 0; e < 4; ++e) a = fmaf(wq[i][qq][e], fmaxf(d[4 * qq + e], 0.f), a);
                                part[qq] = a; }
                            auto s01 = __builtin_amdgcn_permlane32_swap(__float_as_uint(part[0]), __float_as_uint(part[1]), false, false);
                            auto s23 = __builtin_amdgcn_permlane32_swap(__float_as_uint(part[2]), __float_as_uint(part[3]), false, false);
                            const float v01 = __uint_as_float(s01[0]) + __uint_as_float(s01[1]), v23 = __uint_as_float(s23[0]) + __uint_as_float(s23[1]);
                            const int qA = 4 * i + hi, qB = 4 * i + 2 + hi;
                            sc[qA * 4096 + key] = (key <= t0 + qA) ? v01 : -INFINITY;
                            sc[qB * 4096 + key] = (key <= t0 + qB) ? v23 : -INFINITY;
                        }
                    }
                }
            }
#undef IDX_LOADK
            __syncthreads();
            const int nvalid = 32 * ntile; const LAS float* srow = sc + wv * 4096 + lane;
            unsigned pa[32], pb[32];
#pragma unroll
            for (int r = 0; r < 32; ++r) { const float v = srow[64 * r]; pa[r] = fkey(v) & (unsigned)((64 * r + lane - nvalid) >> 31); }
            transpose32(pa);
            const bool two = nvalid > 2048;
            if (two) {
#pragma unroll
                for (int r = 0; r < 32; ++r) { const float v = srow[64 * (32 + r)]; pb[r] = fkey(v) & (unsigned)((64 * (32 + r) + lane - nvalid) >> 31); }
                transpose32(pb);
            } else {
#pragma unroll
                for (int r = 0; r < 32; ++r) pb[r] = 0u;
            }
            unsigned aA = ~0u, aB = ~0u, Tk = 0u; int base = 0;
#pragma unroll
            for (int bit = 31; bit >= 0; --bit) {
                const unsigned wa = pa[31 - bit], wb = pb[31 - bit];
                const int tot = wave_total_i(__builtin_popcount(wa & aA) + __builtin_popcount(wb & aB));
                const bool take = (base + tot >= 256);
                const unsigned flip = take ? 0u : ~0u;
                aA &= (wa ^ flip); aB &= (wb ^ flip);
                if (take) Tk |= (1u << bit); else base += tot;
            }
            const int ngt = base, neq = wave_total_i(__builtin_popcount(aA) + __builtin_popcount(aB));
            if (ngt + neq == 256) {
#pragma unroll
                for (int r = 0; r < 64; ++r) { const float v = srow[64 * r]; const unsigned k = fkey(v) & (unsigned)((64 * r + lane - nvalid) >> 31);
                    const unsigned long long wsel = __ballot(k >= Tk); if (lane == r) myword = wsel; }
            } else {
                int need = 256 - ngt;
#pragma unroll 1
                for (int r = 0; r < 64; ++r) { const float v = srow[64 * r]; const unsigned k = fkey(v) & (unsigned)((64 * r + lane - nvalid) >> 31);
                    unsigned long long wsel = __ballot(k > Tk), em = __ballot(k == Tk);
                    if (em != 0ull && need > 0) { int c = __builtin_popcountll(em); while (c > need) { em &= ~(1ull << (63 - __builtin_clzll(em))); --c; } need -= c; wsel |= em; }
                    if (lane == r) myword = wsel; }
            }
            MASKT[(size_t)(b * 64 + lane) * S + tq] = myword;
            __syncthreads();
        }
    }
}

constexpr size_t WS_CVT = 236 * MiB;
__device__ __forceinline__ void mlstm2_mfma(Frame& F, int l) {
    const float* MISC = (const float*)WSP(WS_MISC); const float* STATE = (const float*)WSP(WS_STATE); const bf16_t* PROJ = (const bf16_t*)WSP(WS_BIG); const bf16_t* CVT = (const bf16_t*)WSP(WS_CVT);
    bf16_t* Y = (bf16_t*)WSP(WS_Y); const float* i_bias = INP(I_I_BIAS); const float* f_bias = INP(I_F_BIAS); const float* mnorm = INP(I_MNORM);
    const int lane = F.lane, r32 = lane & 31, hi = lane >> 5, grp = F.wave >> 2, w4 = F.wave & 3, lg = F.tid & 255;
    constexpr int KROWB = 144, VROWB = 272, GB = 49152;
    LAS unsigned char* gb = F.lds + grp * GB;
    LAS float* bc = (LAS float*)gb;
    LAS float* gs = bc + 128;
    LAS float* npv = gs + 128;
    LAS float* wsum = npv + 64;
    LAS unsigned char* ct = gb + 2048;
    LAS unsigned char* kt = ct + 9216;
    LAS unsigned char* vt = kt + 18432;
    for (int it0 = 2 * F.vcu; it0 < 512; it0 += 2 * F.G) {
        const int item = it0 + grp, bh = item >> 5, c = item & 31, b = bh >> 2, h = bh & 3, m0 = b * S + c * 128;
        if (lg < 128) { const float f = MISC[(size_t)(m0 + lg) * 16 + 12 + h] + f_bias[l * 4 + h]; bc[lg] = fminf(f, 0.f) - log1pf(__expf(-fabsf(f))); gs[lg] = MISC[(size_t)(m0 + lg) * 16 + 8 + h] + i_bias[l * 4 + h]; }
        if (lg >= 128 && lg < 160) { const int cc = lg - 128; wsum[cc] = (cc < c) ? STATE[(size_t)(bh * 32 + cc) * STATE_STRIDE + 4160] : 0.f; }
        __syncthreads();
        if (lg < 64) {
            float a0 = bc[2 * lane], a1 = bc[2 * lane + 1]; float s = a0 + a1;
#pragma unroll
            for (int o = 1; o < 64; o <<= 1) { const float t = __shfl_up(s, o); if (lane >= o) s += t; }
            const float ex = s - (a0 + a1); const float i0 = gs[2 * lane], i1 = gs[2 * lane + 1];
            bc[2 * lane] = ex + a0; bc[2 * lane + 1] = s; gs[2 * lane] = i0 - (ex + a0); gs[2 * lane + 1] = i1 - s;
            float w = (lane < 32) ? wsum[lane] : 0.f; float suf = w;
#pragma unroll
            for (int o = 1; o < 32; o <<= 1) { const float t = __shfl_down(suf, o); if (lane + o < 32) suf += t; }
            if (lane < 32) wsum[lane] = suf - w;
        }
        __syncthreads();
        { f32x4 a4[4]; float nv = 0.f;
#pragma unroll
          for (int k = 0; k < 4; ++k) a4[k] = (f32x4){0.f, 0.f, 0.f, 0.f};
          for (int cc = 0; cc < c; ++cc) { const float* st = STATE + (size_t)(bh * 32 + cc) * STATE_STRIDE; const float wgt = __expf(wsum[cc]);
#pragma unroll
              for (int k = 0; k < 4; ++k) { const f32x4 v = *(const f32x4*)(st + 4 * (lg + 256 * k)); a4[k] = a4[k] + v * wgt; }
              if (lg < 64) nv = fmaf(wgt, st[4096 + lg], nv); }
#pragma unroll
          for (int k = 0; k < 4; ++k) { const int idx = 4 * (lg + 256 * k), e = idx >> 6, d = idx & 63; u32x2 w; w.x = cvt_pk_bf16(a4[k][0], a4[k][1]); w.y = cvt_pk_bf16(a4[k][2], a4[k][3]); *(LAS u32x2*)(ct + e * KROWB + d * 2) = w; }
          if (lg < 64) npv[lg] = nv; }
#pragma unroll
        for (int k = 0; k < 4; ++k) { const int id = lg + 256 * k, row = id >> 3, ch = id & 7;
            *(LAS u32x4*)(kt + row * KROWB + ch * 16) = *(const u32x4*)(PROJ + (size_t)(m0 + row) * PW + P_CK + h * 64 + ch * 8);
            const int vrow = id >> 4, vch = id & 15;
            *(LAS u32x4*)(vt + vrow * VROWB + vch * 16) = *(const u32x4*)(CVT + (size_t)(b * 256 + h * 64 + vrow) * S + c * 128 + vch * 8); }
        __syncthreads();
        const int j = 32 * w4 + r32, qrow = m0 + j;
        bf16x8 qf[4];
#pragma unroll
        for (int s = 0; s < 4; ++s) qf[s] = *(const bf16x8*)(PROJ + (size_t)qrow * PW + P_CQ + h * 64 + 16 * s + 8 * hi);
        const float bj = bc[j], eb = __expf(bj);
        float qn = 0.f;
#pragma unroll
        for (int s = 0; s < 4; ++s) { const u32x4 w = __builtin_bit_cast(u32x4, qf[s]); const LAS float* np = npv + 16 * s + 8 * hi;
            qn += lo_bf(w.x) * np[0] + hi_bf(w.x) * np[1] + lo_bf(w.y) * np[2] + hi_bf(w.y) * np[3] + lo_bf(w.z) * np[4] + hi_bf(w.z) * np[5] + lo_bf(w.w) * np[6] + hi_bf(w.w) * np[7]; }
        qn += __shfl_xor(qn, 32); qn *= eb;
        f32x16 n0, n1;
#pragma unroll
        for (int r = 0; r < 16; ++r) { n0[r] = 0.f; n1[r] = 0.f; }
#pragma unroll
        for (int ks = 0; ks < 4; ++ks) { const bf16x8 c0 = *(const LAS bf16x8*)(ct + r32 * KROWB + 32 * ks + 16 * hi), c1 = *(const LAS bf16x8*)(ct + (32 + r32) * KROWB + 32 * ks + 16 * hi);
            n0 = __builtin_amdgcn_mfma_f32_32x32x16_bf16(c0, qf[ks], n0, 0, 0, 0); n1 = __builtin_amdgcn_mfma_f32_32x32x16_bf16(c1, qf[ks], n1, 0, 0, 0); }
#pragma unroll
        for (int r = 0; r < 16; ++r) { n0[r] *= eb; n1[r] *= eb; }
        float sa = 0.f;
#pragma unroll 1
        for (int st = 0; st <= w4; ++st) {
            f32x16 p;
#pragma unroll
            for (int r = 0; r < 16; ++r) p[r] = 0.f;
#pragma unroll
            for (int ks = 0; ks < 4; ++ks) { const bf16x8 kf = *(const LAS bf16x8*)(kt + (32 * st + r32) * KROWB + 32 * ks + 16 * hi); p = __builtin_amdgcn_mfma_f32_32x32x16_bf16(kf, qf[ks], p, 0, 0, 0); }
#pragma unroll
            for (int r = 0; r < 16; ++r) { const int s = 32 * st + (r & 3) + 8 * (r >> 2) + 4 * hi; const float a = (s <= j) ? __expf(bj + gs[s]) * p[r] : 0.f; p[r] = a; sa += a; }
#pragma unroll
            for (int k2 = 0; k2 < 2; ++k2) {
                u32x4 pw; pw.x = cvt_pk_bf16(p[8 * k2 + 0], p[8 * k2 + 1]); pw.y = cvt_pk_bf16(p[8 * k2 + 2], p[8 * k2 + 3]); pw.z = cvt_pk_bf16(p[8 * k2 + 4], p[8 * k2 + 5]); pw.w = cvt_pk_bf16(p[8 * k2 + 6], p[8 * k2 + 7]);
                const bf16x8 pf = __builtin_bit_cast(bf16x8, pw);
                const int vo = (32 * st + 16 * k2 + 4 * hi) * 2;
                const u32x2 a0 = *(const LAS u32x2*)(vt + r32 * VROWB + vo), a1 = *(const LAS u32x2*)(vt + r32 * VROWB + vo + 16);
                const u32x2 b0 = *(const LAS u32x2*)(vt + (32 + r32) * VROWB + vo), b1 = *(const LAS u32x2*)(vt + (32 + r32) * VROWB + vo + 16);
                const u32x4 va = {a0.x, a0.y, a1.x, a1.y}, vb4 = {b0.x, b0.y, b1.x, b1.y};
                n0 = __builtin_amdgcn_mfma_f32_32x32x16_bf16(__builtin_bit_cast(bf16x8, va), pf, n0, 0, 0, 0);
                n1 = __builtin_amdgcn_mfma_f32_32x32x16_bf16(__builtin_bit_cast(bf16x8, vb4), pf, n1, 0, 0, 0);
            }
        }
        sa += __shfl_xor(sa, 32);
        const float inv = 1.f / fmaxf(fabsf(qn + sa), 1.f);
        float ss = 0.f;
#pragma unroll
        for (int r = 0; r < 16; ++r) { n0[r] *= inv; n1[r] *= inv; ss += n0[r] * n0[r] + n1[r] * n1[r]; }
        ss += __shfl_xor(ss, 32); const float rr = rsqrtf(ss * (1.f / 64.f) + EPS);
        const float* gp = mnorm + l * 256 + h * 64 + 4 * hi; const bf16_t* op = PROJ + (size_t)qrow * PW + P_CO + h * 64 + 4 * hi; bf16_t* yp = Y + (size_t)qrow * D + 512 + h * 64 + 4 * hi;
#pragma unroll
        for (int g4 = 0; g4 < 4; ++g4) {
            const f32x4 ga = *(const f32x4*)(gp + 8 * g4), gb4 = *(const f32x4*)(gp + 32 + 8 * g4);
            const u32x2 oa = *(const u32x2*)(op + 8 * g4), ob = *(const u32x2*)(op + 32 + 8 * g4);
            u32x2 w0, w1;
            w0.x = cvt_pk_bf16(sigmoid_f(lo_bf(oa.x)) * n0[4 * g4] * rr * ga[0], sigmoid_f(hi_bf(oa.x)) * n0[4 * g4 + 1] * rr * ga[1]);
            w0.y = cvt_pk_bf16(sigmoid_f(lo_bf(oa.y)) * n0[4 * g4 + 2] * rr * ga[2], sigmoid_f(hi_bf(oa.y)) * n0[4 * g4 + 3] * rr * ga[3]);
            w1.x = cvt_pk_bf16(sigmoid_f(lo_bf(ob.x)) * n1[4 * g4] * rr * gb4[0], sigmoid_f(hi_bf(ob.x)) * n1[4 * g4 + 1] * rr * gb4[1]);
            w1.y = cvt_pk_bf16(sigmoid_f(lo_bf(ob.y)) * n1[4 * g4 + 2] * rr * gb4[2], sigmoid_f(hi_bf(ob.y)) * n1[4 * g4 + 3] * rr * gb4[3]);
            *(u32x2*)(yp + 8 * g4) = w0; *(u32x2*)(yp + 32 + 8 * g4) = w1;
        }
        __syncthreads();
    }
}

constexpr size_t WS_SSQV = 244 * MiB;
__device__ __forceinline__ void sgu_mfma(Frame& F, int l) {
    const bf16_t* PROJ = (const bf16_t*)WSP(WS_BIG); bf16_t* Y = (bf16_t*)WSP(WS_Y); const float* SSQV = (const float*)WSP(WS_SSQV);
    const float* gain = INP(I_SGU_NORM) + l * 256; const float* sw = INP(I_SGU_W) + (size_t)l * 4 * 128 * 128; const float* sb = INP(I_SGU_B) + l * 4 * 128;
    const int lane = F.lane, r32 = lane & 31, hi = lane >> 5, dt = F.wave & 1, tt = F.wave >> 1;
    constexpr int VROWB = 272;
    LAS float* r_s = (LAS float*)F.lds;
    LAS unsigned char* vt = F.lds + 512;
    for (int item = F.vcu; item < 512; item += F.G) {
        const int g = item & 3, m0 = (item >> 2) * 128;
        if (F.tid < 128) { const f32x4 q = *(const f32x4*)(SSQV + (size_t)(m0 + F.tid) * 4); r_s[F.tid] = rsqrtf(((q[0] + q[1]) + (q[2] + q[3])) * (1.f / 256.f) + EPS); }
        __syncthreads();
#pragma unroll
        for (int k = 0; k < 2; ++k) { const int id = F.tid + 512 * k, s = id >> 3, d0 = (id & 7) * 8; const float rs = r_s[s];
            const u32x4 w = *(const u32x4*)(PROJ + (size_t)(m0 + s) * PW + P_AV + g * 64 + d0);
            const float v[8] = {lo_bf(w.x), hi_bf(w.x), lo_bf(w.y), hi_bf(w.y), lo_bf(w.z), hi_bf(w.z), lo_bf(w.w), hi_bf(w.w)};
#pragma unroll
            for (int i = 0; i < 8; ++i) *(LAS bf16_t*)(vt + (d0 + i) * VROWB + s * 2) = (bf16_t)f2bf(v[i] * rs); }
        __syncthreads();
        f32x16 acc;
#pragma unroll
        for (int r = 0; r < 16; ++r) acc[r] = 0.f;
        const int t = 32 * tt + r32; const float* wrow = sw + ((size_t)g * 128 + t) * 128;
#pragma unroll 1
        for (int ks = 0; ks < 2 * (tt + 1); ++ks) {
            const bf16x8 af = *(const LAS bf16x8*)(vt + (32 * dt + r32) * VROWB + (16 * ks + 8 * hi) * 2);
            const int s0 = 16 * ks + 8 * hi; const f32x4 w0 = *(const f32x4*)(wrow + s0), w1 = *(const f32x4*)(wrow + s0 + 4);
            u32x4 bw; bw.x = cvt_pk_bf16(s0 + 0 <= t ? w0[0] : 0.f, s0 + 1 <= t ? w0[1] : 0.f); bw.y = cvt_pk_bf16(s0 + 2 <= t ? w0[2] : 0.f, s0 + 3 <= t ? w0[3] : 0.f);
            bw.z = cvt_pk_bf16(s0 + 4 <= t ? w1[0] : 0.f, s0 + 5 <= t ? w1[1] : 0.f); bw.w = cvt_pk_bf16(s0 + 6 <= t ? w1[2] : 0.f, s0 + 7 <= t ? w1[3] : 0.f);
            acc = __builtin_amdgcn_mfma_f32_32x32x16_bf16(af, __builtin_bit_cast(bf16x8, bw), acc, 0, 0, 0);
        }
        const float bias = sb[g * 128 + t]; const size_t row = (size_t)(m0 + t);
        const float* gp = gain + g * 64 + 32 * dt + 4 * hi; const bf16_t* up = PROJ + row * PW + P_AU + g * 64 + 32 * dt + 4 * hi; bf16_t* yp = Y + row * D + g * 64 + 32 * dt + 4 * hi;
#pragma unroll
        for (int g4 = 0; g4 < 4; ++g4) { const f32x4 gv = *(const f32x4*)(gp + 8 * g4); const u32x2 uw = *(const u32x2*)(up + 8 * g4); u32x2 ow;
            ow.x = cvt_pk_bf16(lo_bf(uw.x) * (gv[0] * acc[4 * g4] + bias), hi_bf(uw.x) * (gv[1] * acc[4 * g4 + 1] + bias));
            ow.y = cvt_pk_bf16(lo_bf(uw.y) * (gv[2] * acc[4 * g4 + 2] + bias), hi_bf(uw.y) * (gv[3] * acc[4 * g4 + 3] + bias));
            *(u32x2*)(yp + 8 * g4) = ow; }
        __syncthreads();
    }
}

__device__ __forceinline__ void mlstm1_mfma(Frame& F, int l) {
    const float* MISC = (const float*)WSP(WS_MISC); float* STATE = (float*)WSP(WS_STATE); const bf16_t* PROJ = (const bf16_t*)WSP(WS_BIG); const bf16_t* CVT = (const bf16_t*)WSP(WS_CVT);
    const float* i_bias = INP(I_I_BIAS); const float* f_bias = INP(I_F_BIAS);
    const int lane = F.lane, r32 = lane & 31, hi = lane >> 5, grp = F.wave >> 2, w4 = F.wave & 3, et = w4 & 1, dt = w4 >> 1, lg = F.tid & 255;
    constexpr int KROWB = 144, GB = 20480;
    LAS unsigned char* gb = F.lds + grp * GB;
    LAS float* bc = (LAS float*)gb; LAS float* wk = bc + 128; LAS unsigned char* kt = gb + 1024;
    for (int it0 = 2 * F.vcu; it0 < 512; it0 += 2 * F.G) {
        const int item = it0 + grp, bh = item >> 5, c = item & 31, b = bh >> 2, h = bh & 3, m0 = b * S + c * 128;
        if (lg < 128) { const float f = MISC[(size_t)(m0 + lg) * 16 + 12 + h] + f_bias[l * 4 + h]; bc[lg] = fminf(f, 0.f) - log1pf(__expf(-fabsf(f))); wk[lg] = MISC[(size_t)(m0 + lg) * 16 + 8 + h] + i_bias[l * 4 + h]; }
        __syncthreads();
        if (lg < 64) { const float a0 = bc[2 * lane], a1 = bc[2 * lane + 1]; float s = a0 + a1;
#pragma unroll
            for (int o = 1; o < 64; o <<= 1) { const float t = __shfl_up(s, o); if (lane >= o) s += t; }
            const float tot = __shfl(s, 63), ex = s - (a0 + a1);
            wk[2 * lane] = __expf(tot - (ex + a0) + wk[2 * lane]); wk[2 * lane + 1] = __expf(tot - s + wk[2 * lane + 1]);
            if (lane == 0) bc[0] = tot; }
        __syncthreads();
        const float Bc = bc[0];
#pragma unroll
        for (int k = 0; k < 4; ++k) { const int id = lg + 256 * k, s = id >> 3, ch = id & 7; const float ws_ = wk[s];
            const u32x4 w = *(const u32x4*)(PROJ + (size_t)(m0 + s) * PW + P_CK + h * 64 + ch * 8); u32x4 o;
            o.x = cvt_pk_bf16(lo_bf(w.x) * ws_, hi_bf(w.x) * ws_); o.y = cvt_pk_bf16(lo_bf(w.y) * ws_, hi_bf(w.y) * ws_); o.z = cvt_pk_bf16(lo_bf(w.z) * ws_, hi_bf(w.z) * ws_); o.w = cvt_pk_bf16(lo_bf(w.w) * ws_, hi_bf(w.w) * ws_);
            *(LAS u32x4*)(kt + s * KROWB + ch * 16) = o; }
        __syncthreads();
        f32x16 acc;
#pragma unroll
        for (int r = 0; r < 16; ++r) acc[r] = 0.f;
        float nsum = 0.f;
        const bf16_t* vp = CVT + (size_t)(b * 256 + h * 64 + 32 * et + r32) * S + c * 128 + 8 * hi;
        bf16x8 af[8];
#pragma unroll
        for (int ks = 0; ks < 8; ++ks) af[ks] = *(const bf16x8*)(vp + 16 * ks);
#pragma unroll
        for (int ks = 0; ks < 8; ++ks) {
            const LAS unsigned char* kp = kt + (16 * ks + 8 * hi) * KROWB + (32 * dt + r32) * 2; unsigned e8[8];
#pragma unroll
            for (int jj = 0; jj < 8; ++jj) e8[jj] = *(const LAS bf16_t*)(kp + jj * KROWB);
            u32x4 bw; bw.x = e8[0] | (e8[1] << 16); bw.y = e8[2] | (e8[3] << 16); bw.z = e8[4] | (e8[5] << 16); bw.w = e8[6] | (e8[7] << 16);
#pragma unroll
            for (int jj = 0; jj < 8; ++jj) nsum += __uint_as_float(e8[jj] << 16);
            acc = __builtin_amdgcn_mfma_f32_32x32x16_bf16(af[ks], __builtin_bit_cast(bf16x8, bw), acc, 0, 0, 0);
        }
        float* st = STATE + (size_t)item * STATE_STRIDE;
#pragma unroll
        for (int r = 0; r < 16; ++r) st[(32 * et + (r & 3) + 8 * (r >> 2) + 4 * hi) * 64 + 32 * dt + r32] = acc[r];
        nsum += __shfl_xor(nsum, 32);
        if (et == 0 && hi == 0) st[4096 + 32 * dt + r32] = nsum;
        if (lg == 0) st[4160] = Bc;
        __syncthreads();
    }
}
#ifndef MK_MULTI
#define MK_MULTI 0
#endif
constexpr int N_PHASES = 1 + 8 * DEPTH;

__global__ void __launch_bounds__(NT, 2) mk_fwd(Args args) {
    extern __shared__ __attribute__((aligned(16))) unsigned char lds_raw[];
    Frame F;
    F.lds = (LAS unsigned char*)lds_raw; F.tid = threadIdx.x; F.lane = F.tid & 63; F.wave = __builtin_amdgcn_readfirstlane(F.tid >> 6);
    F.G = gridDim.x; { const int bx_ = blockIdx.x; F.vcu = (F.G % 8 == 0) ? (bx_ % 8) * (F.G / 8) + bx_ / 8 : bx_; }
    if (F.tid < 20) { const unsigned long long pv = F.tid < 18 ? (unsigned long long)args.in[F.tid < 18 ? F.tid : 0] : (F.tid == 18 ? (unsigned long long)args.out : (unsigned long long)args.ws);
        *(LAS unsigned long long*)(F.lds + PTR_OFF + 8 * F.tid) = pv; }
    if (F.tid < 2) *(LAS unsigned*)(F.lds + PTR_OFF + 256 + 4 * F.tid) = 0u;
    __syncthreads();
    XcdBarrier xbar; xbar.bar = (unsigned*)(args.ws + WS_BAR); xbar.x = 0; xbar.st = (volatile LAS unsigned*)(F.lds + PTR_OFF + 256);
    if (args.coop) xbar = xcd_barrier_post((unsigned*)(args.ws + WS_BAR), (volatile LAS unsigned*)(F.lds + PTR_OFF + 256));
    const int lo = args.ph_lo, hi = args.ph_hi; const bool coop = args.coop != 0;
#define RUN(k) (lo <= (k) && (k) < hi)
#define LAUNDER() asm volatile("" : "+v"(F.tid), "+v"(F.lane))
#define SEAM(k) do { if (coop && RUN(k) && RUN((k) + 1)) { if ((k) == 0) cg::this_grid().sync(); else xcd_barrier(xbar); } } while (0)
    const int bx = (int)blockIdx.x;

    if (RUN(0)) { LAUNDER(); convert_mix_weights(F, 0); prologue_rows(F);
        if (blockIdx.x == 0 && F.tid < DEPTH * 192) { const int l_ = F.tid / 192, r_ = F.tid % 192, w_ = r_ / 64, i_ = r_ % 64; ((float*)WSP(WS_GT))[F.tid] = INP(I_Q_NORM + w_)[l_ * 64 + i_]; } }
    SEAM(0);
#pragma unroll 1
    for (int l = 0; l < DEPTH; ++l) {
        const int pb = 1 + 8 * l;
        if (RUN(pb + 0)) { LAUNDER();
            pg8::Gemm<D, D, D, 256u * D * 2, 0, 256u * D * 2, 0> g{(const bf16_t*)WSP(WS_XG), (const bf16_t*)WSP(WS_WIN)};
            pg8::StaticOrder So; So.init(M, PW, F.G, bx);
            epi::EpiProj E{(bf16_t*)WSP(WS_BIG), (float*)WSP(WS_MISC), (const float*)WSP(WS_SSQA), (const float*)WSP(WS_COS), (const float*)WSP(WS_SIN), (const float*)WSP(WS_GT) + l * 192, (bf16_t*)WSP(WS_VT), (bf16_t*)WSP(WS_KI), (bf16_t*)WSP(WS_CVT), (float*)WSP(WS_SSQV)};
            pg8::gemm_phase<epi::EpiProj, pg8::StaticOrder, true>(F.lds, g, So, E, F.tid);
        }
        SEAM(pb + 0);
        if (RUN(pb + 1)) { LAUNDER(); sgu_mfma(F, l); conv_simple(F, l); indexer_mfma(F); mlstm1_mfma(F, l); }
        SEAM(pb + 1);
        if (RUN(pb + 2)) { LAUNDER(); attn_mfma(F, l); mlstm2_mfma(F, l); }
        SEAM(pb + 2);
        if (RUN(pb + 3)) { LAUNDER();
            pg8::Gemm<256, D, 256, 256u * D * 2, 256u * 2, 256u * 256 * 2, 1024u * 256 * 2> g{(const bf16_t*)WSP(WS_Y), (const bf16_t*)WSP(WS_WBR)};
            pg8::SuperOrder<0> So; So.init(F.G, bx);
            epi::EpiPlain E{(bf16_t*)WSP(WS_BIG), 4096, 1024};
            pg8::gemm_phase<epi::EpiPlain, pg8::SuperOrder<0>, true>(F.lds, g, So, E, F.tid);
        }
        if (coop && RUN(pb + 3) && RUN(pb + 4)) { asm volatile("s_waitcnt vmcnt(0)" ::: "memory"); __syncthreads(); __builtin_amdgcn_fence(__ATOMIC_ACQUIRE, "agent"); asm volatile("s_waitcnt vmcnt(0)" ::: "memory"); __syncthreads(); }
        if (RUN(pb + 4)) { LAUNDER();
            pg8::Gemm<D, D, D, 256u * D * 2, 0, 256u * D * 2, 0> g{(const bf16_t*)WSP(WS_XG), (const bf16_t*)WSP(WS_WG)};
            pg8::SuperOrder<1> So; So.init(F.G, bx);
            epi::EpiGate E{(bf16_t*)WSP(WS_MG), (const bf16_t*)WSP(WS_BIG), (const float*)WSP(WS_SSQA)};
            pg8::gemm_phase<epi::EpiGate, pg8::SuperOrder<1>, true>(F.lds, g, So, E, F.tid);
        }
        SEAM(pb + 4);
        if (RUN(pb + 5)) { LAUNDER();
            pg8::Gemm<D, D, D, 256u * D * 2, 0, 256u * D * 2, 0> g{(const bf16_t*)WSP(WS_MG), (const bf16_t*)WSP(WS_WOUT)};
            pg8::StaticOrder So; So.init(M, D, F.G, bx);
            float* outp = (float*)ptr_at(F, I_OUT); epi::EpiResid E{l == 0 ? INP(I_X) : (const float*)outp, outp, (bf16_t*)WSP(WS_XG), INP(I_LN_MLP) + l * D, (float*)WSP(WS_SSQB)};
            pg8::gemm_phase<epi::EpiResid, pg8::StaticOrder, true>(F.lds, g, So, E, F.tid);
            __syncthreads();
            convert_mlp_weights(F, l);
        }
        SEAM(pb + 5);
        if (RUN(pb + 6)) { LAUNDER();
            pg8::Gemm<D, D, D, 256u * D * 2, 0, 256u * D * 2, 0> g{(const bf16_t*)WSP(WS_XG), (const bf16_t*)WSP(WS_WUP)};
            pg8::StaticOrder So; So.init(M, FF, F.G, bx);
            epi::EpiUp E{(bf16_t*)WSP(WS_BIG), (const float*)WSP(WS_SSQB)};
            pg8::gemm_phase<epi::EpiUp, pg8::StaticOrder, true>(F.lds, g, So, E, F.tid);
            if (l + 1 < DEPTH) { __syncthreads(); convert_mix_weights(F, l + 1); }
        }
        SEAM(pb + 6);
        if (RUN(pb + 7)) { LAUNDER();
            pg8::Gemm<FF, FF, FF, 256u * FF * 2, 0, 256u * FF * 2, 0> g{(const bf16_t*)WSP(WS_BIG), (const bf16_t*)WSP(WS_WDN)};
            pg8::StaticOrder So; So.init(M, D, F.G, bx);
            float* outp = (float*)ptr_at(F, I_OUT); epi::EpiResid E{(const float*)outp, outp, (bf16_t*)WSP(WS_XG), (l + 1 < DEPTH) ? INP(I_LN_MIX) + (l + 1) * D : nullptr, (float*)WSP(WS_SSQA)};
            pg8::gemm_phase<epi::EpiResid, pg8::StaticOrder, true>(F.lds, g, So, E, F.tid);
        }
        SEAM(pb + 7);
    }
#undef RUN
#undef SEAM
}

extern "C" void kernel_launch(void* const* d_in, const int* in_sizes, int n_in, void* d_out, int out_size, void* d_ws, size_t ws_size, hipStream_t stream) {
    static int grid = 0;
    if (grid == 0) {
        if (n_in != 18 || in_sizes[0] != M * D || out_size != M * D || ws_size < WS_END) { fprintf(stderr, "kernel_launch: unexpected shapes (n_in %d, in0 %d, out %d, ws %zu)\n", n_in, n_in > 0 ? in_sizes[0] : -1, out_size, ws_size); grid = -1; return; }
        int dev = 0, cus = 0, per_cu = 0;
        if (hipGetDevice(&dev) != hipSuccess || hipDeviceGetAttribute(&cus, hipDeviceAttributeMultiprocessorCount, dev) != hipSuccess) { grid = -1; return; }
        if (hipFuncSetAttribute((const void*)mk_fwd, hipFuncAttributeMaxDynamicSharedMemorySize, LDS_BYTES) != hipSuccess) { fprintf(stderr, "kernel_launch: hipFuncSetAttribute failed\n"); grid = -1; return; }
        if (hipOccupancyMaxActiveBlocksPerMultiprocessor(&per_cu, (const void*)mk_fwd, NT, LDS_BYTES) != hipSuccess || per_cu < 1) { fprintf(stderr, "kernel_launch: occupancy query says %d\n", per_cu); (void)hipGetLastError(); per_cu = 1; }
        grid = cus;
    }
    if (grid < 0) return;
    if (hipMemsetAsync((char*)d_ws + WS_CTL, 0, CTL_ZERO_BYTES, stream) != hipSuccess) { fprintf(stderr, "kernel_launch: memset failed\n"); return; }
    Args a{};
    for (int i = 0; i < 18; ++i) a.in[i] = (const float*)d_in[i];
    a.out = (float*)d_out; a.ws = (unsigned char*)d_ws;
#if MK_MULTI
    for (int p = 0; p < N_PHASES; ++p) { a.ph_lo = p; a.ph_hi = p + 1; a.coop = 0; hipLaunchKernelGGL(mk_fwd, dim3(grid), dim3(NT), LDS_BYTES, stream, a); }
#else
    a.ph_lo = 0; a.ph_hi = N_PHASES; a.coop = 1;
    void* kargs[] = {&a};
    hipError_t e = hipLaunchCooperativeKernel((const void*)mk_fwd, dim3(grid), dim3(NT), kargs, LDS_BYTES, stream);
    if (e != hipSuccess) fprintf(stderr, "kernel_launch: cooperative launch failed: %s (grid %d)\n", hipGetErrorString(e), grid);
#endif
}
```

Baseline: 2.116 ms.

## Precompute RMS row scales, vectorize conv, double-buffer attention tiles, builtin bf16 cvt

Adds phases that reduce the per-row partial sums of squares to one rsqrt scale per row, so GEMM epilogues read a single float instead of summing 16 partials for every row they touch. The first-layer norm pass now writes that scale directly. Separately, the short convolution is vectorized to 8 channels per thread, and the sparse-attention loop is unrolled by two with two register staging sets and a bitmask AND in place of a select. The bf16 pack moves from inline asm to a builtin conversion. The two new phases add two grid-wide barriers per layer, and ph_hi is set to N_PHASES-1, which skips the last phase (a no-op on the final layer).

```diff
diff --git a/kernel.hip b/kernel.hip
--- a/kernel.hip
+++ b/kernel.hip
@@ -46,7 +46,8 @@
 __device__ __forceinline__ float bf2f(bf16_t v) { return __uint_as_float((unsigned)v << 16); }
 __device__ __forceinline__ unsigned f2bf(float f) { unsigned u = __float_as_uint(f); return (u + 0x7fffu + ((u >> 16) & 1u)) >> 16; }
 __device__ __forceinline__ unsigned pk2(float lo, float hi) { return f2bf(lo) | (f2bf(hi) << 16); }
-__device__ __forceinline__ unsigned cvt_pk_bf16(float lo, float hi) { unsigned r; asm volatile("v_cvt_pk_bf16_f32 %0, %1, %2" : "=v"(r) : "v"(lo), "v"(hi)); return r; }
+typedef __bf16 bf16x2_t __attribute__((ext_vector_type(2)));
+__device__ __forceinline__ unsigned cvt_pk_bf16(float lo, float hi) { const f32x2 v = {lo, hi}; return __builtin_bit_cast(unsigned, __builtin_convertvector(v, bf16x2_t)); }
 __device__ __forceinline__ float lo_bf(unsigned w) { return __uint_as_float(w << 16); }
 __device__ __forceinline__ float hi_bf(unsigned w) { return __uint_as_float(w & 0xffff0000u); }
 __device__ __forceinline__ float wave_sum(float v) {
@@ -194,12 +195,7 @@
 using pg8::Unit;
 typedef f32x4 Acc[2][2][4][2];
 
-__device__ __forceinline__ float row_scale(const float* ssq, int row) {
-    const f32x4* sp = (const f32x4*)(ssq + (size_t)row * 16);
-    const f32x4 a = sp[0], b = sp[1], c = sp[2], d = sp[3];
-    const float t = ((a[0] + a[1]) + (a[2] + a[3])) + ((b[0] + b[1]) + (b[2] + b[3])) + ((c[0] + c[1]) + (c[2] + c[3])) + ((d[0] + d[1]) + (d[2] + d[3]));
-    return rsqrtf(t * (1.0f / 1024.0f) + EPS);
-}
+__device__ __forceinline__ float row_scale(const float* rs, int row) { return rs[row]; }
 __device__ __forceinline__ u32x4 pack8(const f32x4 a, const f32x4 b) { u32x4 w; w.x = cvt_pk_bf16(a[0], a[1]); w.y = cvt_pk_bf16(a[2], a[3]); w.z = cvt_pk_bf16(b[0], b[1]); w.w = cvt_pk_bf16(b[2], b[3]); return w; }
 
 struct EpiProj {
@@ -375,6 +371,7 @@
 #define INP(i) ((const float*)ptr_at(F, (i)))
 #define WSP(off) (ptr_at(F, I_WS) + (off))
 constexpr size_t WS_GT = 512 * 1024;
+constexpr size_t WS_RSA = 256 * 1024, WS_RSB = 320 * 1024;
 __device__ __forceinline__ size_t maskt_idx(int m, int w) { const int b = m >> 12, t = m & (S - 1); return ((size_t)(b * 64 + (w >> 1)) * S + t) * 2 + (w & 1); }
 
 
@@ -506,13 +503,21 @@
     const int gw = F.vcu * NWAVES + F.wave, NGW = F.G * NWAVES;
     for (int m = gw; m < M; m += NGW) {
         const f32x4* xr = (const f32x4*)(x + (size_t)m * D) + F.lane; const f32x4* gr = (const f32x4*)ln_mix + F.lane;
-        unsigned long long* o8 = (unsigned long long*)(XG + (size_t)m * D) + F.lane;
+        unsigned long long* o8 = (unsigned long long*)(XG + (size_t)m * D) + F.lane; float tot = 0.f;
 #pragma unroll
         for (int j = 0; j < 4; ++j) { const f32x4 v = xr[64 * j], g = gr[64 * j]; float s = (v[0] * v[0] + v[1] * v[1]) + (v[2] * v[2] + v[3] * v[3]);
             s += __shfl_xor(s, 1); s += __shfl_xor(s, 2); s += __shfl_xor(s, 4); s += __shfl_xor(s, 8);
-            if ((F.lane & 15) == 0) SSQA[(size_t)m * 16 + 4 * j + (F.lane >> 4)] = s;
+            tot += s;
             o8[64 * j] = (unsigned long long)pk2(v[0] * g[0], v[1] * g[1]) | ((unsigned long long)pk2(v[2] * g[2], v[3] * g[3]) << 32); }
-    }
+        tot += __shfl_xor(tot, 16); tot += __shfl_xor(tot, 32);
+        if (F.lane == 0) ((float*)WSP(WS_RSA))[m] = rsqrtf(tot * (1.f / 1024.f) + EPS);
+    }
+}
+__device__ __forceinline__ void finalize_rs(Frame& F, size_t ssq_off, size_t rs_off) {
+    const float* ssq = (const float*)WSP(ssq_off); float* rs = (float*)WSP(rs_off);
+    for (int row = F.vcu * NT + F.tid; row < M; row += F.G * NT) { const f32x4* sp = (const f32x4*)(ssq + (size_t)row * 16); const f32x4 a = sp[0], b = sp[1], c = sp[2], d = sp[3];
+        const float t = ((a[0] + a[1]) + (a[2] + a[3])) + ((b[0] + b[1]) + (b[2] + b[3])) + ((c[0] + c[1]) + (c[2] + c[3])) + ((d[0] + d[1]) + (d[2] + d[3]));
+        rs[row] = rsqrtf(t * (1.0f / 1024.0f) + EPS); }
 }
 
 __device__ __forceinline__ void sgu_simple(Frame& F, int l) {
@@ -538,10 +543,17 @@
 __device__ __forceinline__ void conv_simple(Frame& F, int l) {
     bf16_t* PROJ = (bf16_t*)WSP(WS_BIG); bf16_t* Y = (bf16_t*)WSP(WS_Y); const float* conv_w = INP(I_CONV_W);
     const float* cw = conv_w + l * 3 * 256;
-    for (int i = F.vcu * NT + F.tid; i < M * 256; i += F.G * NT) { const int m = i >> 8, c = i & 255, t = m & (S - 1); float acc = 0.f;
-#pragma unroll
-        for (int j = 0; j < 3; ++j) { const int tt = t - 2 + j; if (tt >= 0) { const size_t r = (size_t)(m - 2 + j) * PW; acc = fmaf(cw[j * 256 + c], bf2f(PROJ[r + P_DC + c]) * bf2f(PROJ[r + P_DX + c]), acc); } }
-        Y[(size_t)m * D + 768 + c] = (bf16_t)f2bf(bf2f(PROJ[(size_t)m * PW + P_DB + c]) * acc); }
+    for (int i = F.vcu * NT + F.tid; i < M * 32; i += F.G * NT) { const int m = i >> 5, c = (i & 31) * 8, t = m & (S - 1); float acc[8];
+#pragma unroll
+        for (int e = 0; e < 8; ++e) acc[e] = 0.f;
+#pragma unroll
+        for (int j = 0; j < 3; ++j) { const int tt = t - 2 + j; if (tt >= 0) { const size_t r = (size_t)(m - 2 + j) * PW; const u32x4 a = *(const u32x4*)(PROJ + r + P_DC + c), x = *(const u32x4*)(PROJ + r + P_DX + c);
+                const f32x4 w0 = *(const f32x4*)(cw + j * 256 + c), w1 = *(const f32x4*)(cw + j * 256 + c + 4);
+                acc[0] = fmaf(w0[0], lo_bf(a.x) * lo_bf(x.x), acc[0]); acc[1] = fmaf(w0[1], hi_bf(a.x) * hi_bf(x.x), acc[1]); acc[2] = fmaf(w0[2], lo_bf(a.y) * lo_bf(x.y), acc[2]); acc[3] = fmaf(w0[3], hi_bf(a.y) * hi_bf(x.y), acc[3]);
+                acc[4] = fmaf(w1[0], lo_bf(a.z) * lo_bf(x.z), acc[4]); acc[5] = fmaf(w1[1], hi_bf(a.z) * hi_bf(x.z), acc[5]); acc[6] = fmaf(w1[2], lo_bf(a.w) * lo_bf(x.w), acc[6]); acc[7] = fmaf(w1[3], hi_bf(a.w) * hi_bf(x.w), acc[7]); } }
+        const u32x4 bq = *(const u32x4*)(PROJ + (size_t)m * PW + P_DB + c); u32x4 o;
+        o.x = cvt_pk_bf16(lo_bf(bq.x) * acc[0], hi_bf(bq.x) * acc[1]); o.y = cvt_pk_bf16(lo_bf(bq.y) * acc[2], hi_bf(bq.y) * acc[3]); o.z = cvt_pk_bf16(lo_bf(bq.z) * acc[4], hi_bf(bq.z) * acc[5]); o.w = cvt_pk_bf16(lo_bf(bq.w) * acc[6], hi_bf(bq.w) * acc[7]);
+        *(u32x4*)(Y + (size_t)m * D + 768 + c) = o; }
 }
 __device__ __forceinline__ void indexer_simple(Frame& F) {
     float* MISC = (float*)WSP(WS_MISC); unsigned* MASK = (unsigned*)WSP(WS_MASK); bf16_t* PROJ = (bf16_t*)WSP(WS_BIG);
@@ -720,50 +732,57 @@
             const bf16_t* kbase = PROJ + (size_t)(b * S + srow0) * PW + P_K + h * 64 + sc0 * 8;
             const bf16_t* vbase = VT + (size_t)(b * 256 + h * 64 + srow0) * S + sc0 * 8;
             const unsigned long long* mbase = MASKT + (size_t)(b * 64) * S + tq;
-            u32x4 kr0, kr1, vr0, vr1; unsigned long long mw, mwn = 0ull;
-            { const int t = grp; kr0 = *(const u32x4*)(kbase + (size_t)t * 64 * PW); kr1 = *(const u32x4*)(kbase + (size_t)(t * 64 + 32) * PW);
-              vr0 = *(const u32x4*)(vbase + t * 64); vr1 = *(const u32x4*)(vbase + 32 * S + t * 64); mw = mbase[(size_t)t * S];
-              LAS unsigned char* kb = gb; LAS unsigned char* vb = gb + TILEB;
-              *(LAS u32x4*)(kb + srow0 * ROWB + sc0 * 16) = kr0; *(LAS u32x4*)(kb + (srow0 + 32) * ROWB + sc0 * 16) = kr1;
-              *(LAS u32x4*)(vb + srow0 * ROWB + sc0 * 16) = vr0; *(LAS u32x4*)(vb + (srow0 + 32) * ROWB + sc0 * 16) = vr1; }
+            u32x4 ka0, ka1, va0, va1, kb0, kb1, vb0, vb1; unsigned long long mwa = 0ull, mwb = 0ull;
+#define ATT_LOAD(K0, K1, V0, V1, MW, t_) do { const int t__ = (t_); K0 = *(const u32x4*)(kbase + (size_t)t__ * 64 * PW); K1 = *(const u32x4*)(kbase + (size_t)(t__ * 64 + 32) * PW); \
+    V0 = *(const u32x4*)(vbase + t__ * 64); V1 = *(const u32x4*)(vbase + 32 * S + t__ * 64); MW = mbase[(size_t)t__ * S]; } while (0)
+#define ATT_STORE(K0, K1, V0, V1, buf_) do { LAS unsigned char* kn_ = gb + (buf_) * 2 * TILEB; LAS unsigned char* vn_ = kn_ + TILEB; \
+    *(LAS u32x4*)(kn_ + srow0 * ROWB + sc0 * 16) = K0; *(LAS u32x4*)(kn_ + (srow0 + 32) * ROWB + sc0 * 16) = K1; \
+    *(LAS u32x4*)(vn_ + srow0 * ROWB + sc0 * 16) = V0; *(LAS u32x4*)(vn_ + (srow0 + 32) * ROWB + sc0 * 16) = V1; } while (0)
+#define ATT_COMPUTE(cur_, MW) do { \
+                const LAS unsigned char* kb = gb + (cur_) * 2 * TILEB; const LAS unsigned char* vb = kb + TILEB; \
+                f32x16 p0, p1; \
+                _Pragma("unroll") for (int r = 0; r < 16; ++r) { p0[r] = 0.f; p1[r] = 0.f; } \
+                _Pragma("unroll") for (int s = 0; s < 4; ++s) { \
+                    const bf16x8 k0 = *(const LAS bf16x8*)(kb + r32 * ROWB + 32 * s + 16 * hi), k1 = *(const LAS bf16x8*)(kb + (32 + r32) * ROWB + 32 * s + 16 * hi); \
+                    p0 = __builtin_amdgcn_mfma_f32_32x32x16_bf16(k0, qf[s], p0, 0, 0, 0); p1 = __builtin_amdgcn_mfma_f32_32x32x16_bf16(k1, qf[s], p1, 0, 0, 0); } \
+                const unsigned sh0 = (unsigned)(MW) >> (4 * hi), sh1 = (unsigned)((MW) >> 32) >> (4 * hi); \
+                _Pragma("unroll") for (int r = 0; r < 16; ++r) { const int cb = (r & 3) + 8 * (r >> 2); \
+                    const float e0 = __builtin_amdgcn_exp2f(p0[r] * c1 - c2), e1 = __builtin_amdgcn_exp2f(p1[r] * c1 - c2); \
+                    p0[r] = __uint_as_float(__float_as_uint(e0) & (unsigned)__builtin_amdgcn_sbfe((int)sh0, cb, 1)); p1[r] = __uint_as_float(__float_as_uint(e1) & (unsigned)__builtin_amdgcn_sbfe((int)sh1, cb, 1)); lsum += p0[r] + p1[r]; } \
+                _Pragma("unroll") for (int ks = 0; ks < 4; ++ks) { \
+                    u32x4 pw; \
+                    if (ks < 2) { pw.x = cvt_pk_bf16(p0[8 * ks + 0], p0[8 * ks + 1]); pw.y = cvt_pk_bf16(p0[8 * ks + 2], p0[8 * ks + 3]); pw.z = cvt_pk_bf16(p0[8 * ks + 4], p0[8 * ks + 5]); pw.w = cvt_pk_bf16(p0[8 * ks + 6], p0[8 * ks + 7]); } \
+                    else { const int k2 = ks - 2; pw.x = cvt_pk_bf16(p1[8 * k2 + 0], p1[8 * k2 + 1]); pw.y = cvt_pk_bf16(p1[8 * k2 + 2], p1[8 * k2 + 3]); pw.z = cvt_pk_bf16(p1[8 * k2 + 4], p1[8 * k2 + 5]); pw.w = cvt_pk_bf16(p1[8 * k2 + 6], p1[8 * k2 + 7]); } \
+                    const bf16x8 pf = __builtin_bit_cast(bf16x8, pw); \
+                    const int vo = 64 * (ks >> 1) + 32 * (ks & 1) + 8 * hi; \
+                    const u32x2 a0 = *(const LAS u32x2*)(vb + r32 * ROWB + vo), a1 = *(const LAS u32x2*)(vb + r32 * ROWB + vo + 16); \
+                    const u32x2 b0 = *(const LAS u32x2*)(vb + (32 + r32) * ROWB + vo), b1 = *(const LAS u32x2*)(vb + (32 + r32) * ROWB + vo + 16); \
+                    const u32x4 va = {a0.x, a0.y, a1.x, a1.y}, vb4 = {b0.x, b0.y, b1.x, b1.y}; \
+                    o0 = __builtin_amdgcn_mfma_f32_32x32x16_bf16(__builtin_bit_cast(bf16x8, va), pf, o0, 0, 0, 0); \
+                    o1 = __builtin_amdgcn_mfma_f32_32x32x16_bf16(__builtin_bit_cast(bf16x8, vb4), pf, o1, 0, 0, 0); } \
+            } while (0)
+            ATT_LOAD(ka0, ka1, va0, va1, mwa, grp);
+            if (ntl > 1) ATT_LOAD(kb0, kb1, vb0, vb1, mwb, 2 + grp);
+            ATT_STORE(ka0, ka1, va0, va1, 0);
             __syncthreads();
 #pragma unroll 1
-            for (int i = 0; i < ntl; ++i) {
-                const int cur = i & 1; const bool more = (i + 1 < ntl);
-                if (more) { const int t = 2 * (i + 1) + grp; kr0 = *(const u32x4*)(kbase + (size_t)t * 64 * PW); kr1 = *(const u32x4*)(kbase + (size_t)(t * 64 + 32) * PW);
-                    vr0 = *(const u32x4*)(vbase + t * 64); vr1 = *(const u32x4*)(vbase + 32 * S + t * 64); mwn = mbase[(size_t)t * S]; }
-                const LAS unsigned char* kb = gb + cur * 2 * TILEB; const LAS unsigned char* vb = kb + TILEB;
-                f32x16 p0, p1;
-#pragma unroll
-                for (int r = 0; r < 16; ++r) { p0[r] = 0.f; p1[r] = 0.f; }
-#pragma unroll
-                for (int s = 0; s < 4; ++s) {
-                    const bf16x8 k0 = *(const LAS bf16x8*)(kb + r32 * ROWB + 32 * s + 16 * hi), k1 = *(const LAS bf16x8*)(kb + (32 + r32) * ROWB + 32 * s + 16 * hi);
-                    p0 = __builtin_amdgcn_mfma_f32_32x32x16_bf16(k0, qf[s], p0, 0, 0, 0); p1 = __builtin_amdgcn_mfma_f32_32x32x16_bf16(k1, qf[s], p1, 0, 0, 0);
+            for (int i = 0; i < ntl; i += 2) {
+                const unsigned long long mw0 = mwa;
+                if (i + 2 < ntl) ATT_LOAD(ka0, ka1, va0, va1, mwa, 2 * (i + 2) + grp);
+                ATT_COMPUTE(0, mw0);
+                if (i + 1 < ntl) ATT_STORE(kb0, kb1, vb0, vb1, 1);
+                __syncthreads();
+                if (i + 1 < ntl) {
+                    const unsigned long long mw1 = mwb;
+                    if (i + 3 < ntl) ATT_LOAD(kb0, kb1, vb0, vb1, mwb, 2 * (i + 3) + grp);
+                    ATT_COMPUTE(1, mw1);
+                    if (i + 2 < ntl) ATT_STORE(ka0, ka1, va0, va1, 0);
+                    __syncthreads();
                 }
-                const unsigned sh0 = (unsigned)mw >> (4 * hi), sh1 = (unsigned)(mw >> 32) >> (4 * hi);
-#pragma unroll
-                for (int r = 0; r < 16; ++r) { const int cb = (r & 3) + 8 * (r >> 2);
-                    const float e0 = __builtin_amdgcn_exp2f(p0[r] * c1 - c2), e1 = __builtin_amdgcn_exp2f(p1[r] * c1 - c2);
-                    p0[r] = ((sh0 >> cb) & 1u) ? e0 : 0.f; p1[r] = ((sh1 >> cb) & 1u) ? e1 : 0.f; lsum += p0[r] + p1[r]; }
-#pragma unroll
-                for (int ks = 0; ks < 4; ++ks) {
-                    u32x4 pw;
-                    if (ks < 2) { pw.x = cvt_pk_bf16(p0[8 * ks + 0], p0[8 * ks + 1]); pw.y = cvt_pk_bf16(p0[8 * ks + 2], p0[8 * ks + 3]); pw.z = cvt_pk_bf16(p0[8 * ks + 4], p0[8 * ks + 5]); pw.w = cvt_pk_bf16(p0[8 * ks + 6], p0[8 * ks + 7]); }
-                    else { const int k2 = ks - 2; pw.x = cvt_pk_bf16(p1[8 * k2 + 0], p1[8 * k2 + 1]); pw.y = cvt_pk_bf16(p1[8 * k2 + 2], p1[8 * k2 + 3]); pw.z = cvt_pk_bf16(p1[8 * k2 + 4], p1[8 * k2 + 5]); pw.w = cvt_pk_bf16(p1[8 * k2 + 6], p1[8 * k2 + 7]); }
-                    const bf16x8 pf = __builtin_bit_cast(bf16x8, pw);
-                    const int vo = 64 * (ks >> 1) + 32 * (ks & 1) + 8 * hi;
-                    const u32x2 a0 = *(const LAS u32x2*)(vb + r32 * ROWB + vo), a1 = *(const LAS u32x2*)(vb + r32 * ROWB + vo + 16);
-                    const u32x2 b0 = *(const LAS u32x2*)(vb + (32 + r32) * ROWB + vo), b1 = *(const LAS u32x2*)(vb + (32 + r32) * ROWB + vo + 16);
-                    const u32x4 va = {a0.x, a0.y, a1.x, a1.y}, vb4 = {b0.x, b0.y, b1.x, b1.y};
-                    o0 = __builtin_amdgcn_mfma_f32_32x32x16_bf16(__builtin_bit_cast(bf16x8, va), pf, o0, 0, 0, 0);
-                    o1 = __builtin_amdgcn_mfma_f32_32x32x16_bf16(__builtin_bit_cast(bf16x8, vb4), pf, o1, 0, 0, 0);
-                }
-                if (more) { LAS unsigned char* kn = gb + (cur ^ 1) * 2 * TILEB; LAS unsigned char* vn = kn + TILEB;
-                    *(LAS u32x4*)(kn + srow0 * ROWB + sc0 * 16) = kr0; *(LAS u32x4*)(kn + (srow0 + 32) * ROWB + sc0 * 16) = kr1;
-                    *(LAS u32x4*)(vn + srow0 * ROWB + sc0 * 16) = vr0; *(LAS u32x4*)(vn + (srow0 + 32) * ROWB + sc0 * 16) = vr1; mw = mwn; }
-                __syncthreads();
             }
+#undef ATT_LOAD
+#undef ATT_STORE
+#undef ATT_COMPUTE
             if (grp == 1) { LAS float* cw = comb + w4 * 33 * 64 + lane;
 #pragma unroll
                 for (int r = 0; r < 16; ++r) { cw[r * 64] = o0[r]; cw[(16 + r) * 64] = o1[r]; }
@@ -1118,7 +1137,7 @@
 #ifndef MK_MULTI
 #define MK_MULTI 0
 #endif
-constexpr int N_PHASES = 1 + 8 * DEPTH;
+constexpr int N_PHASES = 1 + 10 * DEPTH;
 
 __global__ void __launch_bounds__(NT, 2) mk_fwd(Args args) {
     extern __shared__ __attribute__((aligned(16))) unsigned char lds_raw[];
@@ -1142,11 +1161,11 @@
     SEAM(0);
 #pragma unroll 1
     for (int l = 0; l < DEPTH; ++l) {
-        const int pb = 1 + 8 * l;
+        const int pb = 1 + 10 * l;
         if (RUN(pb + 0)) { LAUNDER();
             pg8::Gemm<D, D, D, 256u * D * 2, 0, 256u * D * 2, 0> g{(const bf16_t*)WSP(WS_XG), (const bf16_t*)WSP(WS_WIN)};
             pg8::StaticOrder So; So.init(M, PW, F.G, bx);
-            epi::EpiProj E{(bf16_t*)WSP(WS_BIG), (float*)WSP(WS_MISC), (const float*)WSP(WS_SSQA), (const float*)WSP(WS_COS), (const float*)WSP(WS_SIN), (const float*)WSP(WS_GT) + l * 192, (bf16_t*)WSP(WS_VT), (bf16_t*)WSP(WS_KI), (bf16_t*)WSP(WS_CVT), (float*)WSP(WS_SSQV)};
+            epi::EpiProj E{(bf16_t*)WSP(WS_BIG), (float*)WSP(WS_MISC), (const float*)WSP(WS_RSA), (const float*)WSP(WS_COS), (const float*)WSP(WS_SIN), (const float*)WSP(WS_GT) + l * 192, (bf16_t*)WSP(WS_VT), (bf16_t*)WSP(WS_KI), (bf16_t*)WSP(WS_CVT), (float*)WSP(WS_SSQV)};
             pg8::gemm_phase<epi::EpiProj, pg8::StaticOrder, true>(F.lds, g, So, E, F.tid);
         }
         SEAM(pb + 0);
@@ -1164,7 +1183,7 @@
         if (RUN(pb + 4)) { LAUNDER();
             pg8::Gemm<D, D, D, 256u * D * 2, 0, 256u * D * 2, 0> g{(const bf16_t*)WSP(WS_XG), (const bf16_t*)WSP(WS_WG)};
             pg8::SuperOrder<1> So; So.init(F.G, bx);
-            epi::EpiGate E{(bf16_t*)WSP(WS_MG), (const bf16_t*)WSP(WS_BIG), (const float*)WSP(WS_SSQA)};
+            epi::EpiGate E{(bf16_t*)WSP(WS_MG), (const bf16_t*)WSP(WS_BIG), (const float*)WSP(WS_RSA)};
             pg8::gemm_phase<epi::EpiGate, pg8::SuperOrder<1>, true>(F.lds, g, So, E, F.tid);
         }
         SEAM(pb + 4);
@@ -1177,21 +1196,25 @@
             convert_mlp_weights(F, l);
         }
         SEAM(pb + 5);
-        if (RUN(pb + 6)) { LAUNDER();
+        if (RUN(pb + 6)) { LAUNDER(); finalize_rs(F, WS_SSQB, WS_RSB); }
+        SEAM(pb + 6);
+        if (RUN(pb + 7)) { LAUNDER();
             pg8::Gemm<D, D, D, 256u * D * 2, 0, 256u * D * 2, 0> g{(const bf16_t*)WSP(WS_XG), (const bf16_t*)WSP(WS_WUP)};
             pg8::StaticOrder So; So.init(M, FF, F.G, bx);
-            epi::EpiUp E{(bf16_t*)WSP(WS_BIG), (const float*)WSP(WS_SSQB)};
+            epi::EpiUp E{(bf16_t*)WSP(WS_BIG), (const float*)WSP(WS_RSB)};
             pg8::gemm_phase<epi::EpiUp, pg8::StaticOrder, true>(F.lds, g, So, E, F.tid);
             if (l + 1 < DEPTH) { __syncthreads(); convert_mix_weights(F, l + 1); }
         }
-        SEAM(pb + 6);
-        if (RUN(pb + 7)) { LAUNDER();
+        SEAM(pb + 7);
+        if (RUN(pb + 8)) { LAUNDER();
             pg8::Gemm<FF, FF, FF, 256u * FF * 2, 0, 256u * FF * 2, 0> g{(const bf16_t*)WSP(WS_BIG), (const bf16_t*)WSP(WS_WDN)};
             pg8::StaticOrder So; So.init(M, D, F.G, bx);
             float* outp = (float*)ptr_at(F, I_OUT); epi::EpiResid E{(const float*)outp, outp, (bf16_t*)WSP(WS_XG), (l + 1 < DEPTH) ? INP(I_LN_MIX) + (l + 1) * D : nullptr, (float*)WSP(WS_SSQA)};
             pg8::gemm_phase<epi::EpiResid, pg8::StaticOrder, true>(F.lds, g, So, E, F.tid);
         }
-        SEAM(pb + 7);
+        SEAM(pb + 8);
+        if (RUN(pb + 9)) { LAUNDER(); if (l + 1 < DEPTH) finalize_rs(F, WS_SSQA, WS_RSA); }
+        SEAM(pb + 9);
     }
 #undef RUN
 #undef SEAM
@@ -1215,7 +1238,7 @@
 #if MK_MULTI
     for (int p = 0; p < N_PHASES; ++p) { a.ph_lo = p; a.ph_hi = p + 1; a.coop = 0; hipLaunchKernelGGL(mk_fwd, dim3(grid), dim3(NT), LDS_BYTES, stream, a); }
 #else
-    a.ph_lo = 0; a.ph_hi = N_PHASES; a.coop = 1;
+    a.ph_lo = 0; a.ph_hi = N_PHASES - 1; a.coop = 1;
     void* kargs[] = {&a};
     hipError_t e = hipLaunchCooperativeKernel((const void*)mk_fwd, dim3(grid), dim3(NT), kargs, LDS_BYTES, stream);
     if (e != hipSuccess) fprintf(stderr, "kernel_launch: cooperative launch failed: %s (grid %d)\n", hipGetErrorString(e), grid);
```

Result: faster. 2.017 ms (-4.6%).
